# Performance work log

Measured on AMD Instinct MI355X. Metric: run time of the kernel, lower is better.

Reference implementation:

```python
"""Hybrid bidirectional encoder trunk: DEPTH layers of parallel head groups.

Each layer: RMSNorm -> one combined input projection whose columns are split among
three head groups (A: grouped-query attention with per-head RMS-normalised q/k and
2-D axial rotary over the token grid; B: multi-head latent attention with low-rank
compressed q/kv and a decoupled axial-rotary key shared across heads; C: differential
attention with learned lambda and symmetric ALiBi) -> concatenation over head groups
-> one output projection -> residual add; then RMSNorm -> gated MLP with a centred
depthwise width-3 convolution between up-projection and activation -> residual add.
A final RMSNorm closes the trunk.

Input  x: (BATCH, SEQ, D_MODEL) float32; per-layer weights stacked on a leading DEPTH axis.
Output   : (BATCH, SEQ, D_MODEL).
"""
import math
import jax, jax.numpy as jnp
from jax import lax
import numpy as np

D_MODEL = 1024
BATCH = 8
SEQ = 4096
DEPTH = 2

GRID_W = 64
Q_BLOCK = 128
HEAD_DIM = 64
N_HEADS_A = 8
N_KV_A = 2
N_HEADS_B = 4
MLA_Q_RANK = 192
MLA_KV_RANK = 128
MLA_NOPE = 64
MLA_ROPE = 32
MLA_V = 64
N_HEADS_C = 4
DIFF_QK = 32
DIFF_V = 64
D_FF = 2816
CONV_W = 3
ROPE_BASE = 10000.0
EPS = 1e-6
A_WIDTH = N_HEADS_A * HEAD_DIM + 2 * N_KV_A * HEAD_DIM
B_WIDTH = MLA_Q_RANK + MLA_KV_RANK + MLA_ROPE
C_WIDTH = 2 * N_HEADS_C * 2 * DIFF_QK + N_HEADS_C * DIFF_V
IN_WIDTH = A_WIDTH + B_WIDTH + C_WIDTH
MIX_WIDTH = N_HEADS_A * HEAD_DIM + N_HEADS_B * MLA_V + N_HEADS_C * DIFF_V


def rmsnorm(x, g):
    xf = x.astype(jnp.float32)
    y = xf * lax.rsqrt(jnp.mean(xf * xf, axis=-1, keepdims=True) + EPS)
    return (y * g.astype(jnp.float32)).astype(x.dtype)


def softmax_f32(logits, scale, dtype):
    return jax.nn.softmax(logits.astype(jnp.float32) * scale, axis=-1).astype(dtype)


def axial_rope_tables(rows, cols, dim):
    nf = dim // 4
    inv = ROPE_BASE ** (-jnp.arange(nf, dtype=jnp.float32) / nf)
    ar = rows.astype(jnp.float32)[:, None] * inv
    ac = cols.astype(jnp.float32)[:, None] * inv
    return (jnp.cos(ar), jnp.sin(ar), jnp.cos(ac), jnp.sin(ac))


def _rotate(v, c, s):
    h = v.shape[-1] // 2
    v1, v2 = v[..., :h], v[..., h:]
    return jnp.concatenate([v1 * c - v2 * s, v2 * c + v1 * s], axis=-1)


def apply_axial_rope(x, tabs):
    S = x.shape[1]
    shp = (S,) + (1,) * (x.ndim - 3) + (-1,)
    cr, sr, cc, sc = [t.reshape(shp) for t in tabs]
    xf = x.astype(jnp.float32)
    half = x.shape[-1] // 2
    out = jnp.concatenate([_rotate(xf[..., :half], cr, sr), _rotate(xf[..., half:], cc, sc)], axis=-1)
    return out.astype(x.dtype)


def to_blocks(x):
    B, S = x.shape[:2]
    return jnp.moveaxis(x.reshape((B, S // Q_BLOCK, Q_BLOCK) + x.shape[2:]), 1, 0)


def from_blocks(o):
    nb, B, blk = o.shape[:3]
    return jnp.moveaxis(o, 0, 1).reshape((B, nb * blk) + o.shape[3:])


def gqa_axial_mixer(qa, ka, va, q_gain, k_gain, tabs):
    B, S, _ = qa.shape
    G = N_HEADS_A // N_KV_A
    q = apply_axial_rope(rmsnorm(qa.reshape(B, S, N_HEADS_A, HEAD_DIM), q_gain), tabs)
    k = apply_axial_rope(rmsnorm(ka.reshape(B, S, N_KV_A, HEAD_DIM), k_gain), tabs)
    v = va.reshape(B, S, N_KV_A, HEAD_DIM)
    scale = HEAD_DIM ** -0.5

    def block(qb):
        qg = qb.reshape(qb.shape[0], Q_BLOCK, N_KV_A, G, HEAD_DIM)
        logits = jnp.einsum('bqkgd,bskd->bkgqs', qg, k)
        p = softmax_f32(logits, scale, v.dtype)
        o = jnp.einsum('bkgqs,bskd->bqkgd', p, v)
        return o.reshape(qb.shape[0], Q_BLOCK, N_HEADS_A * HEAD_DIM)

    return from_blocks(lax.map(block, to_blocks(q)))


def mla_mixer(cq, ckv, kr, q_gain, w_uq, kv_gain, w_ukv, tabs):
    B, S, _ = cq.shape
    q = (rmsnorm(cq, q_gain) @ w_uq).reshape(B, S, N_HEADS_B, MLA_NOPE + MLA_ROPE)
    qn = q[..., :MLA_NOPE]
    qr = apply_axial_rope(q[..., MLA_NOPE:], tabs)
    kv = (rmsnorm(ckv, kv_gain) @ w_ukv).reshape(B, S, N_HEADS_B, MLA_NOPE + MLA_V)
    kn, v = kv[..., :MLA_NOPE], kv[..., MLA_NOPE:]
    kr = apply_axial_rope(kr, tabs)
    scale = (MLA_NOPE + MLA_ROPE) ** -0.5

    def block(args):
        qnb, qrb = args
        logits = jnp.einsum('bqhd,bshd->bhqs', qnb, kn) + jnp.einsum('bqhr,bsr->bhqs', qrb, kr)
        p = softmax_f32(logits, scale, v.dtype)
        return jnp.einsum('bhqs,bshe->bqhe', p, v)

    o = from_blocks(lax.map(block, (to_blocks(qn), to_blocks(qr))))
    return o.reshape(B, S, N_HEADS_B * MLA_V)


def diff_alibi_mixer(qc, kc, vc, lq1, lk1, lq2, lk2, subln, lam_init, pos):
    B, S, _ = qc.shape
    q = qc.reshape(B, S, N_HEADS_C, 2, DIFF_QK)
    k = kc.reshape(B, S, N_HEADS_C, 2, DIFF_QK)
    v = vc.reshape(B, S, N_HEADS_C, DIFF_V)
    f32 = jnp.float32
    lam = (jnp.exp(jnp.sum(lq1.astype(f32) * lk1.astype(f32)))
           - jnp.exp(jnp.sum(lq2.astype(f32) * lk2.astype(f32))) + lam_init)
    slopes = 2.0 ** (-8.0 * jnp.arange(1, N_HEADS_C + 1, dtype=f32) / N_HEADS_C)
    scale = DIFF_QK ** -0.5

    def block(args):
        qb, qp = args
        logits = jnp.einsum('bqhid,bshid->bhiqs', qb, k).astype(f32) * scale
        bias = -slopes[:, None, None, None] * jnp.abs(qp[:, None] - pos[None, :])[None, None]
        p = jax.nn.softmax(logits + bias, axis=-1)
        a = (p[:, :, 0] - lam * p[:, :, 1]).astype(v.dtype)
        return jnp.einsum('bhqs,bshe->bqhe', a, v)

    o = from_blocks(lax.map(block, (to_blocks(q), pos.reshape(S // Q_BLOCK, Q_BLOCK))))
    o = rmsnorm(o, subln) * (1.0 - lam_init)
    return o.reshape(B, S, N_HEADS_C * DIFF_V)


def conv_gated_mlp(h, w_up, conv_w, conv_b, w_down):
    u = h @ w_up
    up = jnp.pad(u, ((0, 0), (1, 1), (0, 0)))
    u = up[:, :-2] * conv_w[0] + up[:, 1:-1] * conv_w[1] + up[:, 2:] * conv_w[2] + conv_b
    g, val = u[..., :D_FF], u[..., D_FF:]
    return (jax.nn.silu(g) * val) @ w_down


def setup_inputs(seed: int = 0) -> dict:
    key = jax.random.key(seed)
    ks = jax.random.split(key, 21)

    def nrm(k, shape, scale):
        return scale * jax.random.normal(k, shape, jnp.float32)

    def gain(k, shape):
        return 1.0 + 0.02 * jax.random.normal(k, shape, jnp.float32)

    L = DEPTH
    return dict(
        x=jax.random.normal(ks[0], (BATCH, SEQ, D_MODEL), jnp.float32),
        norm_attn=gain(ks[1], (L, D_MODEL)),
        w_in=nrm(ks[2], (L, D_MODEL, IN_WIDTH), D_MODEL ** -0.5),
        q_norm_a=gain(ks[3], (L, HEAD_DIM)),
        k_norm_a=gain(ks[4], (L, HEAD_DIM)),
        q_a_norm_b=gain(ks[5], (L, MLA_Q_RANK)),
        w_uq_b=nrm(ks[6], (L, MLA_Q_RANK, N_HEADS_B * (MLA_NOPE + MLA_ROPE)), MLA_Q_RANK ** -0.5),
        kv_a_norm_b=gain(ks[7], (L, MLA_KV_RANK)),
        w_ukv_b=nrm(ks[8], (L, MLA_KV_RANK, N_HEADS_B * (MLA_NOPE + MLA_V)), MLA_KV_RANK ** -0.5),
        lambda_q1_c=nrm(ks[9], (L, DIFF_QK), 0.1),
        lambda_k1_c=nrm(ks[10], (L, DIFF_QK), 0.1),
        lambda_q2_c=nrm(ks[11], (L, DIFF_QK), 0.1),
        lambda_k2_c=nrm(ks[12], (L, DIFF_QK), 0.1),
        subln_c=gain(ks[13], (L, DIFF_V)),
        w_out=nrm(ks[14], (L, MIX_WIDTH, D_MODEL), MIX_WIDTH ** -0.5),
        norm_ffn=gain(ks[15], (L, D_MODEL)),
        w_up=nrm(ks[16], (L, D_MODEL, 2 * D_FF), D_MODEL ** -0.5),
        conv_w=nrm(ks[17], (L, CONV_W, 2 * D_FF), CONV_W ** -0.5),
        conv_b=nrm(ks[18], (L, 2 * D_FF), 0.01),
        w_down=nrm(ks[19], (L, D_FF, D_MODEL), D_FF ** -0.5),
        final_norm=gain(ks[20], (D_MODEL,)),
    )


def reference(x, norm_attn, w_in, q_norm_a, k_norm_a, q_a_norm_b, w_uq_b, kv_a_norm_b, w_ukv_b,
              lambda_q1_c, lambda_k1_c, lambda_q2_c, lambda_k2_c, subln_c, w_out,
              norm_ffn, w_up, conv_w, conv_b, w_down, final_norm):
    B, S, _ = x.shape
    ROWS = S // GRID_W
    rows = jnp.repeat(jnp.arange(ROWS, dtype=jnp.int32), GRID_W)
    cols = jnp.tile(jnp.arange(GRID_W, dtype=jnp.int32), ROWS)
    tabs_a = axial_rope_tables(rows, cols, HEAD_DIM)
    tabs_b = axial_rope_tables(rows, cols, MLA_ROPE)
    pos = jnp.arange(S, dtype=jnp.float32)
    sizes = [N_HEADS_A * HEAD_DIM, N_KV_A * HEAD_DIM, N_KV_A * HEAD_DIM,
             MLA_Q_RANK, MLA_KV_RANK, MLA_ROPE,
             N_HEADS_C * 2 * DIFF_QK, N_HEADS_C * 2 * DIFF_QK, N_HEADS_C * DIFF_V]
    splits = [int(c) for c in np.cumsum(sizes)[:-1]]

    for l in range(DEPTH):
        lam_init = 0.8 - 0.6 * math.exp(-0.3 * l)
        h = rmsnorm(x, norm_attn[l])
        z = h @ w_in[l]
        qa, ka, va, cq, ckv, kr, qc, kc, vc = jnp.split(z, splits, axis=-1)
        o_a = gqa_axial_mixer(qa, ka, va, q_norm_a[l], k_norm_a[l], tabs_a)
        o_b = mla_mixer(cq, ckv, kr, q_a_norm_b[l], w_uq_b[l], kv_a_norm_b[l], w_ukv_b[l], tabs_b)
        o_c = diff_alibi_mixer(qc, kc, vc, lambda_q1_c[l], lambda_k1_c[l], lambda_q2_c[l],
                               lambda_k2_c[l], subln_c[l], lam_init, pos)
        x = x + jnp.concatenate([o_a, o_b, o_c], axis=-1) @ w_out[l]
        h = rmsnorm(x, norm_ffn[l])
        x = x + conv_gated_mlp(h, w_up[l], conv_w[l], conv_b[l], w_down[l])

    return rmsnorm(x, final_norm)
```

## Files before the change

### kernel.hip

```cpp
#include <hip/hip_runtime.h>
#include <hip/hip_cooperative_groups.h>
#include <stdint.h>
#include <math.h>
#include <stdio.h>
namespace cg = cooperative_groups;

typedef unsigned short bf16_t;
typedef short bf16x8 __attribute__((ext_vector_type(8)));
typedef short s16x4 __attribute__((ext_vector_type(4)));
typedef float f32x4 __attribute__((ext_vector_type(4)));
typedef float f32x16 __attribute__((ext_vector_type(16)));
typedef unsigned u32x4 __attribute__((ext_vector_type(4)));
typedef unsigned u32x2 __attribute__((ext_vector_type(2)));
typedef __bf16 bf2_t __attribute__((ext_vector_type(2)));
typedef float f32x2 __attribute__((ext_vector_type(2)));
#define DI __device__ __forceinline__

constexpr int M_TOK = 32768, SEQ = 4096, DM = 1024, INW = 1888, INWP = 2048, DFF = 2816, DFF2 = 5632;
constexpr float EPS = 1e-6f;
constexpr float LOG2E = 1.4426950408889634f;
constexpr int NTHR = 512, NWAVE = NTHR / 64;
constexpr int XLD = 1024 + 64, ALD = DFF + 64;

constexpr size_t SZ_WIN = (size_t)2 * INWP * XLD * 2, SZ_WUQ = (size_t)2 * 512 * 192 * 2, SZ_WUKV = (size_t)2 * 512 * 128 * 2,
                 SZ_WOUT = (size_t)2 * 1024 * XLD * 2, SZ_WUP = (size_t)2 * DFF2 * XLD * 2, SZ_WDN = (size_t)2 * 1024 * ALD * 2;
constexpr size_t OFF_WIN = 0, OFF_WUQ = OFF_WIN + SZ_WIN, OFF_WUKV = OFF_WUQ + SZ_WUQ, OFF_WOUT = OFF_WUKV + SZ_WUKV,
                 OFF_WUP = OFF_WOUT + SZ_WOUT, OFF_WDN = OFF_WUP + SZ_WUP, OFF_TAB = OFF_WDN + SZ_WDN, OFF_XB = OFF_TAB + 16384;
constexpr size_t OFF_SSX = OFF_XB + (size_t)M_TOK * XLD * 2, OFF_SSCQ = OFF_SSX + (size_t)M_TOK * 16 * 4, OFF_SSCKV = OFF_SSCQ + (size_t)M_TOK * 4 * 4,
                 OFF_BIG = OFF_SSCKV + (size_t)M_TOK * 2 * 4;
constexpr size_t OFF_QA = OFF_BIG, OFF_KA = OFF_QA + (size_t)M_TOK * 512 * 2,
                 OFF_VA = OFF_KA + (size_t)M_TOK * 128 * 2, OFF_CQ = OFF_VA + (size_t)M_TOK * 128 * 2, OFF_CKV = OFF_CQ + (size_t)M_TOK * 192 * 2,
                 OFF_QB = OFF_CKV + (size_t)M_TOK * 128 * 2, OFF_KB = OFF_QB + (size_t)M_TOK * 384 * 2, OFF_VB = OFF_KB + (size_t)M_TOK * 384 * 2,
                 OFF_QC = OFF_VB + (size_t)M_TOK * 256 * 2, OFF_KC = OFF_QC + (size_t)M_TOK * 256 * 2, OFF_VC = OFF_KC + (size_t)M_TOK * 256 * 2,
                 OFF_MIX = OFF_VC + (size_t)M_TOK * 256 * 2, OFF_END1 = OFF_MIX + (size_t)M_TOK * XLD * 2;
constexpr size_t OFF_ACT = OFF_BIG, OFF_END2 = OFF_ACT + (size_t)M_TOK * ALD * 2;
constexpr size_t OFF_BAR = ((OFF_END1 > OFF_END2 ? OFF_END1 : OFF_END2) + 255) & ~(size_t)255;
static_assert(OFF_BAR + 16384 <= (size_t)512 * 1024 * 1024, "workspace");

struct Params {
    const float *x, *norm_attn, *w_in, *qn_a, *kn_a, *qan_b, *w_uq, *kvn_b, *w_ukv, *lq1, *lk1, *lq2, *lk2, *subln, *w_out, *norm_ffn, *w_up,
        *conv_w, *conv_b, *w_down, *final_norm;
    float* out;
    unsigned char* ws;
};

DI unsigned pk2(float a, float b) { f32x2 v = {a, b}; bf2_t r = __builtin_convertvector(v, bf2_t); return __builtin_bit_cast(unsigned, r); }
DI void unpack8(u32x4 r, float* v) {
    v[0] = __uint_as_float(r.x << 16); v[1] = __uint_as_float(r.x & 0xffff0000u);
    v[2] = __uint_as_float(r.y << 16); v[3] = __uint_as_float(r.y & 0xffff0000u);
    v[4] = __uint_as_float(r.z << 16); v[5] = __uint_as_float(r.z & 0xffff0000u);
    v[6] = __uint_as_float(r.w << 16); v[7] = __uint_as_float(r.w & 0xffff0000u);
}
DI u32x4 pack8(const float* v) { u32x4 r; r.x = pk2(v[0], v[1]); r.y = pk2(v[2], v[3]); r.z = pk2(v[4], v[5]); r.w = pk2(v[6], v[7]); return r; }
DI int tid_opaque(int wv) { int t; asm volatile("v_mbcnt_lo_u32_b32 %0, -1, 0\n\tv_mbcnt_hi_u32_b32 %0, -1, %0" : "=v"(t)); return t | (wv << 6); }
DI int bid_opaque() { int b = blockIdx.x; asm volatile("" : "+s"(b)); return b; }
DI float shflx(float v, int mask, int lane) { return __int_as_float(__builtin_amdgcn_ds_bpermute((lane ^ mask) << 2, __float_as_int(v))); }
DI float wave_sum(float v, int lane) {
#pragma unroll
    for (int o = 32; o >= 1; o >>= 1) v += shflx(v, o, lane);
    return v;
}

template <bool UPPERM>
DI void prep_weight(const float* __restrict__ W, const float* __restrict__ gain, bf16_t* __restrict__ Wt, int ldw, int K, int N, int Npad, unsigned char* smem, int wv) {
    bf16_t* Ts = (bf16_t*)smem;
    const int tid = tid_opaque(wv);
    const int nkt = K / 64, ntile = (Npad / 64) * nkt;
    for (int t = bid_opaque(); t < ntile; t += gridDim.x) {
        const int n0 = (t / nkt) * 64, k0 = (t % nkt) * 64;
        int ns0 = n0;
        if (UPPERM) { const int j = n0 >> 8, r = n0 & 255; ns0 = (r < 128) ? (128 * j + r) : (DFF + 128 * j + r - 128); }
        const int kr = tid >> 4, nc = (tid & 15) * 4;
#pragma unroll
        for (int hh = 0; hh < 2; ++hh) {
            const int k = k0 + kr + 32 * hh;
            const float gk = gain ? gain[k] : 1.0f;
#pragma unroll
            for (int e = 0; e < 4; ++e) {
                const float v = (n0 + nc + e < N) ? W[(size_t)k * N + ns0 + nc + e] * gk : 0.f;
                Ts[(nc + e) * 72 + kr + 32 * hh] = (bf16_t)(pk2(v, 0.f) & 0xffffu);
            }
        }
        __syncthreads();
        { const int n = tid >> 3, kc = tid & 7; *(u32x4*)(Wt + (size_t)(n0 + n) * ldw + k0 + kc * 8) = *(const u32x4*)(Ts + n * 72 + kc * 8); }
        __syncthreads();
    }
}

DI void convert_x(const float* X, bf16_t* XB, float* SSX, int wv) {
    const int tid_ = tid_opaque(wv);
    const int lane = tid_ & 63, gw = bid_opaque() * NWAVE + (tid_ >> 6), nw = gridDim.x * NWAVE;
    for (int row = gw; row < M_TOK; row += nw) {
        const f32x4* xr = (const f32x4*)(X + (size_t)row * 1024);
        float ss = 0.f;
#pragma unroll
        for (int i = 0; i < 4; ++i) {
            const f32x4 v = xr[lane + 64 * i];
            ss += v[0] * v[0] + v[1] * v[1] + v[2] * v[2] + v[3] * v[3];
            u32x2 w; w.x = pk2(v[0], v[1]); w.y = pk2(v[2], v[3]);
            *(u32x2*)(XB + (size_t)row * XLD + (lane + 64 * i) * 4) = w;
        }
        ss = wave_sum(ss, lane);
        if (lane < 16) SSX[(size_t)row * 16 + lane] = (lane == 0) ? ss : 0.f;
    }
}
DI void final_norm(const bf16_t* XB, float* Out, const float* __restrict__ g, const float* SSX, int wv) {
    const int tid_ = tid_opaque(wv);
    const int lane = tid_ & 63, gw = bid_opaque() * NWAVE + (tid_ >> 6), nw = gridDim.x * NWAVE;
    for (int row = gw; row < M_TOK; row += nw) {
        float ss = (lane < 16) ? SSX[(size_t)row * 16 + lane] : 0.f;
        ss = wave_sum(ss, lane);
        const float rstd = rsqrtf(ss * (1.0f / 1024.0f) + EPS);
        f32x4* orow = (f32x4*)(Out + (size_t)row * 1024);
#pragma unroll
        for (int i = 0; i < 4; ++i) {
            const u32x2 w = *(const u32x2*)(XB + (size_t)row * XLD + (lane + 64 * i) * 4);
            f32x4 r; r[0] = __uint_as_float(w.x << 16); r[1] = __uint_as_float(w.x & 0xffff0000u); r[2] = __uint_as_float(w.y << 16); r[3] = __uint_as_float(w.y & 0xffff0000u);
            const f32x4 gv = ((const f32x4*)g)[lane + 64 * i];
            orow[lane + 64 * i] = r * rstd * gv;
        }
    }
}
DI float row_rstd(const float* ssx, int m) {
    const f32x4* pp = (const f32x4*)(ssx + (size_t)m * 16);
    const f32x4 a = (pp[0] + pp[1]) + (pp[2] + pp[3]);
    return rsqrtf(((a[0] + a[1]) + (a[2] + a[3])) * (1.0f / 1024.0f) + EPS);
}

constexpr int GSTR = 128, GOP = 256 * GSTR;
constexpr int SMEM_BYTES = 4 * GOP;
constexpr int SMEM_CONV = 256 * 264 * 2;
constexpr int SMEM_TOTAL = SMEM_CONV > SMEM_BYTES ? SMEM_CONV : SMEM_BYTES;

DI void gemm_mainloop(const bf16_t* __restrict__ Ab, const unsigned (&aoff)[4], const bool (&av)[4], const bf16_t* __restrict__ Bb, unsigned boff, int ldb, int nk, unsigned char* smem, f32x4 (&acc)[8][4], int tid) {
    const int lane = tid & 63, wid = tid >> 6, wr = wid >> 2, wc = wid & 3;
    const int lrow = tid >> 3, lc = tid & 7;
    u32x4 ra[4], rb[4];
#pragma unroll
    for (int i = 0; i < 8; ++i)
#pragma unroll
        for (int j = 0; j < 4; ++j) acc[i][j] = (f32x4){0.f, 0.f, 0.f, 0.f};
    const u32x4 zero4 = {0u, 0u, 0u, 0u};
#define G_LOAD(KT) { _Pragma("unroll") for (int i = 0; i < 4; ++i) { const u32x4 t_ = *(const u32x4*)((const unsigned char*)Ab + (size_t)(aoff[i] + (unsigned)((KT) * 128))); ra[i] = av[i] ? t_ : zero4; rb[i] = *(const u32x4*)((const unsigned char*)Bb + (size_t)(boff + (unsigned)(i * 128 * ldb) + (unsigned)((KT) * 128))); } }
#define G_WRITE(BUF) { int so_ = (BUF) * 2 * GOP + wboff; asm volatile("" : "+v"(so_)); unsigned char* wb_ = smem + so_; _Pragma("unroll") for (int i = 0; i < 4; ++i) { *(u32x4*)(wb_ + i * 64 * GSTR) = ra[i]; *(u32x4*)(wb_ + GOP + i * 64 * GSTR) = rb[i]; } }
    const int wboff = lrow * GSTR + ((lc ^ (lrow & 7)) << 4);
    const int foff = (lane & 15) * GSTR;
    const int fsw[2] = {(((lane >> 4)) ^ (lane & 7)) << 4, (((lane >> 4) + 4) ^ (lane & 7)) << 4};
    G_LOAD(0);
    G_WRITE(0);
    __syncthreads();
    for (int kt = 0; kt < nk; ++kt) {
        { const int kl = (kt + 1 < nk) ? kt + 1 : nk - 1; G_LOAD(kl); }
        const unsigned char* sa = smem + (kt & 1) * 2 * GOP + wr * 128 * GSTR + foff;
        const unsigned char* sb = smem + (kt & 1) * 2 * GOP + GOP + wc * 64 * GSTR + foff;
        int so_ = ((kt + 1) & 1) * 2 * GOP + wboff; asm volatile("" : "+v"(so_));
        unsigned char* wb_ = smem + so_;
#pragma unroll
        for (int kk = 0; kk < 2; ++kk) {
            bf16x8 af[8], bfr[4];
#pragma unroll
            for (int i = 0; i < 4; ++i) bfr[i] = *(const bf16x8*)(sb + i * 16 * GSTR + fsw[kk]);
#pragma unroll
            for (int i = 0; i < 8; ++i) af[i] = *(const bf16x8*)(sa + i * 16 * GSTR + fsw[kk]);
#pragma unroll
            for (int mi = 0; mi < 8; ++mi) {
#pragma unroll
                for (int ni = 0; ni < 4; ++ni) acc[mi][ni] = __builtin_amdgcn_mfma_f32_16x16x32_bf16(bfr[ni], af[mi], acc[mi][ni], 0, 0, 0);
                if (kk == 1) { if (mi < 4) *(u32x4*)(wb_ + mi * 64 * GSTR) = ra[mi]; else *(u32x4*)(wb_ + GOP + (mi - 4) * 64 * GSTR) = rb[mi - 4]; }
            }
        }
        __builtin_amdgcn_sched_group_barrier(0x008, 32, 0);
#pragma unroll
        for (int g = 0; g < 8; ++g) { __builtin_amdgcn_sched_group_barrier(0x008, 4, 0); __builtin_amdgcn_sched_group_barrier(0x200, 1, 0); }
        __syncthreads();
    }
#undef G_LOAD
#undef G_WRITE
}

template <class Epi>
DI void gemm_tile(const bf16_t* __restrict__ A, int lda, const bf16_t* __restrict__ Bt, int ldb, int K, int m0, int n0, unsigned char* smem, const Epi& epi, int wv) {
    const int tid = tid_opaque(wv), lane = tid & 63, wid = tid >> 6, wr = wid >> 2, wc = wid & 3;
    const int lrow = tid >> 3, lc = tid & 7;
    unsigned aoff[4];
    const bool av[4] = {true, true, true, true};
#pragma unroll
    for (int i = 0; i < 4; ++i) aoff[i] = (unsigned)((lrow + 64 * i) * lda + lc * 8) * 2u;
    const unsigned boff = (unsigned)(lrow * ldb + lc * 8) * 2u;
    f32x4 acc[8][4];
    gemm_mainloop(A + (size_t)m0 * lda, aoff, av, Bt + (size_t)n0 * ldb, boff, ldb, K / 64, smem, acc, tid);
    epi(acc, m0 + wr * 128, n0 + wc * 64, lane);
}

template <class Epi>
DI void gemm_phase(const bf16_t* A, int lda, const bf16_t* Bt, int ldb, int K, int Mrows, int Ncols, unsigned char* smem, const Epi& epi, int wv) {
    const int nN = Ncols / 256, nM = Mrows / 256;
    const int bid = bid_opaque(), G = gridDim.x;
    const int xcd = bid & 7, lb = bid >> 3, nlb = G >> 3, mper = nM >> 3, nloc = mper * nN;
    for (int j = lb; j < nloc; j += nlb) {
        const int g = j / (4 * nN), rem = j - g * 4 * nN;
        const int mt = xcd * mper + g * 4 + (rem & 3), nt = rem >> 2;
        gemm_tile(A, lda, Bt, ldb, K, mt * 256, nt * 256, smem, epi, wv);
    }
}

DI float dot4(f32x4 a) { return (a[0] * a[0] + a[1] * a[1]) + (a[2] * a[2] + a[3] * a[3]); }
DI void st4bf(bf16_t* dst, f32x4 v) { u32x2 w; w.x = pk2(v[0], v[1]); w.y = pk2(v[2], v[3]); *(u32x2*)dst = w; }

template <bool XIN_F32>
struct EpiResid2 {
    const float* Xin; bf16_t* XB; float* SSX;
    DI void operator()(const f32x4 (&acc)[8][4], int mb, int nb, int lane) const {
        const int q = lane >> 4;
#pragma unroll
        for (int mi = 0; mi < 8; ++mi) {
            const int m = mb + mi * 16 + (lane & 15);
            float ss = 0.f;
#pragma unroll
            for (int ni = 0; ni < 4; ++ni) {
                const int col = nb + ni * 16 + q * 4;
                bf16_t* xb = XB + (size_t)m * XLD + col;
                f32x4 r;
                if (XIN_F32) r = *(const f32x4*)(Xin + (size_t)m * 1024 + col);
                else { const u32x2 w = *(const u32x2*)xb; r[0] = __uint_as_float(w.x << 16); r[1] = __uint_as_float(w.x & 0xffff0000u); r[2] = __uint_as_float(w.y << 16); r[3] = __uint_as_float(w.y & 0xffff0000u); }
                r += acc[mi][ni];
                st4bf(xb, r);
                ss += dot4(r);
            }
            ss += shflx(ss, 16, lane); ss += shflx(ss, 32, lane);
            if (q == 0) SSX[(size_t)m * 16 + (nb >> 6)] = ss;
        }
    }
};

struct EpiInProj {
    const float *ssx, *tab, *gq, *gk;
    bf16_t *QA, *KA, *VA, *CQ, *CKV, *KB, *QC, *KC, *VC;
    float *sscq, *ssckv;
    DI void operator()(const f32x4 (&acc)[8][4], int mb, int nb, int lane) const {
        const int q = lane >> 4, ml = lane & 15;
        const float qsA = 0.125f * LOG2E, qsC = 0.17677669529663687f * LOG2E;
        if (nb < 640) {
            const bool isq = nb < 512;
            const int head = isq ? (nb >> 6) : ((nb - 512) >> 6);
            const float* g = isq ? gq : gk;
            f32x4 gv[4];
#pragma unroll
            for (int ni = 0; ni < 4; ++ni) gv[ni] = *(const f32x4*)(g + ni * 16 + q * 4);
#pragma unroll
            for (int mi = 0; mi < 8; ++mi) {
                const int m = mb + mi * 16 + ml, b = m >> 12, s = m & 4095;
                const float rs = row_rstd(ssx, m);
                f32x4 v[4];
                float ss = 0.f;
#pragma unroll
                for (int ni = 0; ni < 4; ++ni) { v[ni] = acc[mi][ni] * rs; ss += dot4(v[ni]); }
                ss += shflx(ss, 16, lane); ss += shflx(ss, 32, lane);
                const float r2 = rsqrtf(ss * (1.0f / 64.0f) + EPS);
#pragma unroll
                for (int ni = 0; ni < 4; ++ni) v[ni] = v[ni] * r2 * gv[ni];
                const float* tr = tab + (s >> 6) * 16 + q * 4;
                const float* tq = tab + (s & 63) * 16 + q * 4;
                const f32x4 c0 = *(const f32x4*)tr, s0 = *(const f32x4*)(tr + 1024), c1 = *(const f32x4*)tq, s1 = *(const f32x4*)(tq + 1024);
                f32x4 o0 = v[0] * c0 - v[1] * s0, o1 = v[1] * c0 + v[0] * s0, o2 = v[2] * c1 - v[3] * s1, o3 = v[3] * c1 + v[2] * s1;
                bf16_t* dst;
                if (isq) { o0 *= qsA; o1 *= qsA; o2 *= qsA; o3 *= qsA; dst = QA + ((size_t)(b * 8 + head) * SEQ + s) * 64 + q * 4; }
                else dst = KA + ((size_t)(b * 2 + head) * SEQ + s) * 64 + q * 4;
                st4bf(dst, o0); st4bf(dst + 16, o1); st4bf(dst + 32, o2); st4bf(dst + 48, o3);
            }
        } else if (nb < 768) {
            const int head = (nb - 640) >> 6;
#pragma unroll
            for (int mi = 0; mi < 8; ++mi) {
                const int m = mb + mi * 16 + ml, b = m >> 12, s = m & 4095;
                const float rs = row_rstd(ssx, m);
                bf16_t* dst = VA + ((size_t)(b * 2 + head) * SEQ + s) * 64 + q * 4;
#pragma unroll
                for (int ni = 0; ni < 4; ++ni) st4bf(dst + ni * 16, acc[mi][ni] * rs);
            }
        } else {
            const bool sq = nb < 1088;
#pragma unroll
            for (int mi = 0; mi < 8; ++mi) {
                const int m = mb + mi * 16 + ml, b = m >> 12, s = m & 4095;
                const float rs = row_rstd(ssx, m);
                float ss = 0.f;
#pragma unroll
                for (int ni = 0; ni < 4; ++ni) {
                    const int n16 = nb + ni * 16;
                    f32x4 v = acc[mi][ni] * rs;
                    if (n16 < 960) { st4bf(CQ + (size_t)m * 192 + (n16 - 768) + q * 4, v); ss += dot4(v); }
                    else if (n16 < 1088) { st4bf(CKV + (size_t)m * 128 + (n16 - 960) + q * 4, v); ss += dot4(v); }
                    else if (n16 < 1120) {
                        f32x4 pr;
#pragma unroll
                        for (int i = 0; i < 4; ++i) pr[i] = shflx(v[i], 32, lane);
                        const int pos = (n16 >= 1104) ? (s & 63) : (s >> 6);
                        const float* tc = tab + 2048 + pos * 8 + (q & 1) * 4;
                        const f32x4 c = *(const f32x4*)tc, sn = *(const f32x4*)(tc + 512);
                        const f32x4 o = (q < 2) ? (v * c - pr * sn) : (v * c + pr * sn);
#pragma unroll
                        for (int hh = 0; hh < 4; ++hh) st4bf(KB + ((size_t)(b * 4 + hh) * SEQ + s) * 96 + 64 + (n16 - 1088) + q * 4, o);
                    } else if (n16 < 1376) { const int c = n16 - 1120 + q * 4; st4bf(QC + ((size_t)(b * 4 + (c >> 6)) * SEQ + s) * 64 + (c & 63), v * qsC); }
                    else if (n16 < 1632) { const int c = n16 - 1376 + q * 4; st4bf(KC + ((size_t)(b * 4 + (c >> 6)) * SEQ + s) * 64 + (c & 63), v); }
                    else if (n16 < 1888) { const int c = n16 - 1632 + q * 4; st4bf(VC + ((size_t)(b * 4 + (c >> 6)) * SEQ + s) * 64 + (c & 63), v); }
                }
                if (sq) {
                    ss += shflx(ss, 16, lane); ss += shflx(ss, 32, lane);
                    if (q == 0) { if (nb < 960) sscq[(size_t)m * 4 + ((nb - 768) >> 6)] = ss; else ssckv[(size_t)m * 2 + ((nb - 960) >> 6)] = ss; }
                }
            }
        }
    }
};
struct EpiMlaQ {
    bf16_t* QB; const float* tab; const float* sscq; float qscale;
    DI void operator()(const f32x4 (&acc)[8][4], int mb, int nb, int lane) const {
#pragma unroll
        for (int mi = 0; mi < 8; ++mi) {
            const int m = mb + mi * 16 + (lane & 15), q = lane >> 4, b = m >> 12, s = m & 4095;
            const f32x4 sp = *(const f32x4*)(sscq + (size_t)m * 4);
            const float rs = rsqrtf((sp[0] + sp[1] + sp[2]) * (1.0f / 192.0f) + EPS) * qscale;
#pragma unroll
            for (int ni = 0; ni < 4; ++ni) {
                const int nt = nb + ni * 16;
                if (nt >= 384) continue;
                const int head = nt / 96, dt = nt - head * 96;
                f32x4 v = acc[mi][ni] * rs;
                f32x4 pr;
#pragma unroll
                for (int i = 0; i < 4; ++i) pr[i] = shflx(v[i], 32, lane);
                if (dt >= 64) {
                    const int pos = (dt >= 80) ? (s & 63) : (s >> 6);
                    const float* tc = tab + 2048 + pos * 8 + (q & 1) * 4;
                    const f32x4 c = *(const f32x4*)tc, sn = *(const f32x4*)(tc + 512);
                    v = (q < 2) ? (v * c - pr * sn) : (v * c + pr * sn);
                }
                st4bf(QB + ((size_t)(b * 4 + head) * SEQ + s) * 96 + dt + q * 4, v);
            }
        }
    }
};
struct EpiMlaKV {
    bf16_t* KB; bf16_t* VB; const float* ssckv;
    DI void operator()(const f32x4 (&acc)[8][4], int mb, int nb, int lane) const {
#pragma unroll
        for (int mi = 0; mi < 8; ++mi) {
            const int m = mb + mi * 16 + (lane & 15), b = m >> 12, s = m & 4095;
            const f32x2 sp = *(const f32x2*)(ssckv + (size_t)m * 2);
            const float rs = rsqrtf((sp[0] + sp[1]) * (1.0f / 128.0f) + EPS);
#pragma unroll
            for (int ni = 0; ni < 4; ++ni) {
                const int n = nb + ni * 16 + (lane >> 4) * 4;
                const int head = n >> 7, d = n & 127;
                const size_t rowi = (size_t)(b * 4 + head) * SEQ + s;
                if (d < 64) st4bf(KB + rowi * 96 + d, acc[mi][ni] * rs);
                else st4bf(VB + rowi * 64 + (d - 64), acc[mi][ni] * rs);
            }
        }
    }
};

DI void up_conv_tile(const bf16_t* __restrict__ XB, const bf16_t* __restrict__ Wt, const float* __restrict__ ssx, const float* __restrict__ cw, const float* __restrict__ cb,
                     bf16_t* __restrict__ ACT, int b, int jt, int nt, unsigned char* smem, int wv) {
    const int tid = tid_opaque(wv), lane = tid & 63, wid = tid >> 6, wr = wid >> 2, wc = wid & 3;
    const int lrow = tid >> 3, lc = tid & 7;
    const int tbase = jt * 254 - 1;
    unsigned aoff[4];
    bool av[4];
#pragma unroll
    for (int i = 0; i < 4; ++i) {
        const int tl = tbase + lrow + 64 * i;
        av[i] = (unsigned)tl < 4096u;
        const int tc = tl < 0 ? 0 : (tl > 4095 ? 4095 : tl);
        aoff[i] = (unsigned)(tc * XLD + lc * 8) * 2u;
    }
    const unsigned boff = (unsigned)(lrow * XLD + lc * 8) * 2u;
    f32x4 acc[8][4];
    gemm_mainloop(XB + (size_t)b * SEQ * XLD, aoff, av, Wt + (size_t)nt * 256 * XLD, boff, XLD, 16, smem, acc, tid);
    bf16_t* T = (bf16_t*)smem;
    constexpr int TLD = 264;
    {
        const int q = lane >> 4, ml = lane & 15;
#pragma unroll
        for (int mi = 0; mi < 8; ++mi) {
            const int il = wr * 128 + mi * 16 + ml, tl = tbase + il;
            const int tc = tl < 0 ? 0 : (tl > 4095 ? 4095 : tl);
            const float rs = row_rstd(ssx, b * SEQ + tc);
#pragma unroll
            for (int ni = 0; ni < 4; ++ni) st4bf(T + il * TLD + wc * 64 + ni * 16 + q * 4, acc[mi][ni] * rs);
        }
    }
    __syncthreads();
    {
        const int cq = tid & 31, rg = tid >> 5, ch = nt * 128 + cq * 4;
        const f32x4 wg0 = *(const f32x4*)(cw + ch), wg1 = *(const f32x4*)(cw + DFF2 + ch), wg2 = *(const f32x4*)(cw + 2 * DFF2 + ch), bg = *(const f32x4*)(cb + ch);
        const f32x4 wv0 = *(const f32x4*)(cw + DFF + ch), wv1 = *(const f32x4*)(cw + DFF2 + DFF + ch), wv2 = *(const f32x4*)(cw + 2 * DFF2 + DFF + ch), bv = *(const f32x4*)(cb + DFF + ch);
#define LD4(R, C) ({ const u32x2 w_ = *(const u32x2*)(T + (R) * TLD + (C)); f32x4 r_; r_[0] = __uint_as_float(w_.x << 16); r_[1] = __uint_as_float(w_.x & 0xffff0000u); r_[2] = __uint_as_float(w_.y << 16); r_[3] = __uint_as_float(w_.y & 0xffff0000u); r_; })
        const int r0 = rg * 16, rm = r0 > 0 ? r0 - 1 : 0;
        f32x4 gm = LD4(rm, cq * 4), vm = LD4(rm, 128 + cq * 4);
        f32x4 g0 = LD4(r0, cq * 4), v0 = LD4(r0, 128 + cq * 4);
#pragma unroll
        for (int rr = 0; rr < 16; ++rr) {
            const int r = r0 + rr, rp = r < 255 ? r + 1 : 255;
            const f32x4 gp = LD4(rp, cq * 4), vp = LD4(rp, 128 + cq * 4);
            const f32x4 gg = wg0 * gm + wg1 * g0 + wg2 * gp + bg;
            const f32x4 vv = wv0 * vm + wv1 * v0 + wv2 * vp + bv;
            f32x4 o;
#pragma unroll
            for (int e = 0; e < 4; ++e) o[e] = gg[e] * __builtin_amdgcn_rcpf(1.0f + __builtin_amdgcn_exp2f(-LOG2E * gg[e])) * vv[e];
            const int tl = tbase + r;
            if (r >= 1 && r <= 254 && tl <= 4095) st4bf(ACT + ((size_t)b * SEQ + tl) * ALD + ch, o);
            gm = g0; g0 = gp; vm = v0; v0 = vp;
        }
#undef LD4
    }
    __syncthreads();
}
DI void up_conv_phase(const bf16_t* XB, const bf16_t* Wt, const float* ssx, const float* cw, const float* cb, bf16_t* ACT, unsigned char* smem, int wv) {
    constexpr int NT = DFF / 128, MT = 17;
    const int bid = bid_opaque(), G = gridDim.x;
    const int xcd = bid & 7, lb = bid >> 3, nlb = G >> 3, nloc = MT * NT, full = (MT / 4) * 4 * NT, gs = MT - (MT / 4) * 4;
    for (int j = lb; j < nloc; j += nlb) {
        int jt, nt;
        if (j < full) { const int g = j / (4 * NT), rem = j - g * 4 * NT; jt = g * 4 + (rem & 3); nt = rem >> 2; }
        else { const int j2 = j - full; jt = (MT / 4) * 4 + j2 % gs; nt = j2 / gs; }
        up_conv_tile(XB, Wt, ssx, cw, cb, ACT, xcd, jt, nt, smem, wv);
    }
}

constexpr int ATT_STAGE = 64 * 208 + 8192;

template <int DQK, bool DIFF>
DI void attn_tile(const unsigned char* cur, int kt, f32x16 (&O)[DIFF ? 2 : 1][2], float (&mrun)[DIFF ? 2 : 1], float (&lsum)[DIFF ? 2 : 1], const bf16x8 (&qf)[DIFF ? 2 : 1][DIFF ? 2 : DQK / 16],
               int kfo, int vfo0, int vfo1, float qpos, float slope2, int h) {
    constexpr int NQT = DIFF ? 2 : 1, KS = DIFF ? 2 : DQK / 16, KSTR = DQK * 2 + 16;
        bf16x8 kfr[2][KS], vfr[2][2][2];
#pragma unroll
        for (int kh = 0; kh < 2; ++kh)
#pragma unroll
            for (int ks = 0; ks < KS; ++ks) kfr[kh][ks] = *(const bf16x8*)(cur + kfo + kh * 32 * KSTR + (ks * 16) * 2);
        if (!DIFF) {
#pragma unroll
            for (int kh = 0; kh < 2; ++kh)
#pragma unroll
                for (int s2 = 0; s2 < 2; ++s2)
#pragma unroll
                    for (int d = 0; d < 2; ++d) {
                        const unsigned char* va = cur + (d ? vfo1 : vfo0) + (kh * 32 + 16 * s2) * 128;
                        const s16x4 lo = __builtin_amdgcn_ds_read_tr16_b64_v4i16((__attribute__((address_space(3))) s16x4*)(va));
                        const s16x4 hi = __builtin_amdgcn_ds_read_tr16_b64_v4i16((__attribute__((address_space(3))) s16x4*)(va + 8 * 128));
                        vfr[kh][s2][d] = __builtin_shufflevector(lo, hi, 0, 1, 2, 3, 4, 5, 6, 7);
                    }
        }
        __builtin_amdgcn_sched_barrier(0);
#pragma unroll
        for (int qt = 0; qt < NQT; ++qt) {
            bf16x8 pf[2][2];
            f32x16 S[2];
#pragma unroll
            for (int kh = 0; kh < 2; ++kh) {
#pragma unroll
                for (int i = 0; i < 16; ++i) S[kh][i] = 0.f;
#pragma unroll
                for (int ks = 0; ks < KS; ++ks) S[kh] = __builtin_amdgcn_mfma_f32_32x32x16_bf16(kfr[kh][ks], qf[qt][ks], S[kh], 0, 0, 0);
            }
            if (DIFF && qt == 0) {
#pragma unroll
                for (int kh = 0; kh < 2; ++kh)
#pragma unroll
                    for (int ks = 0; ks < KS; ++ks) kfr[kh][ks] = *(const bf16x8*)(cur + kfo + kh * 32 * KSTR + (32 + ks * 16) * 2);
            }
            if (DIFF) {
                const float d0 = qpos - (float)(kt * 64 + 4 * h);
#pragma unroll
                for (int kh = 0; kh < 2; ++kh)
#pragma unroll
                    for (int i = 0; i < 16; ++i) S[kh][i] -= slope2 * fabsf(d0 - (float)(kh * 32 + (i & 3) + 8 * (i >> 2)));
            }
            float mx = __builtin_elementwise_maximum(S[0][0], S[1][0]);
#pragma unroll
            for (int i = 1; i < 16; ++i) mx = __builtin_elementwise_maximum(mx, __builtin_elementwise_maximum(S[0][i], S[1][i]));
            { const auto sw = __builtin_amdgcn_permlane32_swap(__float_as_uint(mx), __float_as_uint(mx), false, false); mx = __builtin_elementwise_maximum(__uint_as_float(sw[0]), __uint_as_float(sw[1])); }
            const float rel = mx - mrun[qt];
            const bool need = (rel > 8.0f) || (kt == 0 && rel < -8.0f);
            if (__builtin_amdgcn_ballot_w64(need) != 0ull) {
                const float delta = need ? rel : 0.f;
                const float alpha = (kt == 0) ? 1.0f : __builtin_amdgcn_exp2f(-delta);
                mrun[qt] += delta;
                lsum[qt] *= alpha;
#pragma unroll
                for (int d = 0; d < 2; ++d)
#pragma unroll
                    for (int i = 0; i < 16; ++i) O[qt][d][i] *= alpha;
            }
            float ps = 0.f;
            if (__builtin_amdgcn_ballot_w64(mrun[qt] != 0.f) != 0ull) {
#pragma unroll
                for (int kh = 0; kh < 2; ++kh)
#pragma unroll
                    for (int i = 0; i < 16; ++i) { const float pv = __builtin_amdgcn_exp2f(S[kh][i] - mrun[qt]); S[kh][i] = pv; ps += pv; }
            } else {
#pragma unroll
                for (int kh = 0; kh < 2; ++kh)
#pragma unroll
                    for (int i = 0; i < 16; ++i) { const float pv = __builtin_amdgcn_exp2f(S[kh][i]); S[kh][i] = pv; ps += pv; }
            }
            lsum[qt] += ps;
#pragma unroll
            for (int kh = 0; kh < 2; ++kh)
#pragma unroll
                for (int s2 = 0; s2 < 2; ++s2) {
                    u32x4 w;
                    w.x = pk2(S[kh][8 * s2 + 0], S[kh][8 * s2 + 1]); w.y = pk2(S[kh][8 * s2 + 2], S[kh][8 * s2 + 3]);
                    w.z = pk2(S[kh][8 * s2 + 4], S[kh][8 * s2 + 5]); w.w = pk2(S[kh][8 * s2 + 6], S[kh][8 * s2 + 7]);
                    pf[kh][s2] = __builtin_bit_cast(bf16x8, w);
                }
#pragma unroll
            for (int kh = 0; kh < 2; ++kh)
#pragma unroll
                for (int s2 = 0; s2 < 2; ++s2)
#pragma unroll
                    for (int d = 0; d < 2; ++d) {
                        if (DIFF) {
                            const unsigned char* va = cur + (d ? vfo1 : vfo0) + (kh * 32 + 16 * s2) * 128;
                            const s16x4 lo = __builtin_amdgcn_ds_read_tr16_b64_v4i16((__attribute__((address_space(3))) s16x4*)(va));
                            const s16x4 hi = __builtin_amdgcn_ds_read_tr16_b64_v4i16((__attribute__((address_space(3))) s16x4*)(va + 8 * 128));
                            vfr[kh][s2][d] = __builtin_shufflevector(lo, hi, 0, 1, 2, 3, 4, 5, 6, 7);
                        }
                        O[qt][d] = __builtin_amdgcn_mfma_f32_32x32x16_bf16(vfr[kh][s2][d], pf[kh][s2], O[qt][d], 0, 0, 0);
                    }
            if (DIFF) __builtin_amdgcn_sched_barrier(0);
        }
}

template <int DQK, bool DIFF>
DI void attn_unit(const bf16_t* __restrict__ Qg, const bf16_t* __restrict__ Kg, const bf16_t* __restrict__ Vg, int q0, bf16_t* __restrict__ outp,
                  float slope2, float lam, float outmul, const float* __restrict__ subln, unsigned char* smem, int wv) {
    constexpr int NQT = DIFF ? 2 : 1, KS = DIFF ? 2 : DQK / 16, KSTR = DQK * 2 + 16, CPR = DQK / 8, KCH = (64 * CPR + NTHR - 1) / NTHR, KBYTES = 64 * 208;
    const int tid = tid_opaque(wv), lane = tid & 63, wid = tid >> 6, r = lane & 31, h = lane >> 5;
    const int qrow = q0 + wid * 32 + r;
    bf16x8 qf[NQT][KS];
#pragma unroll
    for (int qt = 0; qt < NQT; ++qt)
#pragma unroll
        for (int ks = 0; ks < KS; ++ks) qf[qt][ks] = *(const bf16x8*)(Qg + (size_t)qrow * DQK + qt * 32 + ks * 16 + h * 8);
    f32x16 O[NQT][2];
    float mrun[NQT], lsum[NQT];
#pragma unroll
    for (int qt = 0; qt < NQT; ++qt) {
        mrun[qt] = 0.f; lsum[qt] = 0.f;
#pragma unroll
        for (int d = 0; d < 2; ++d)
#pragma unroll
            for (int i = 0; i < 16; ++i) O[qt][d][i] = 0.f;
    }
    int koff[KCH], voff;
    bool kval[KCH];
#pragma unroll
    for (int i = 0; i < KCH; ++i) { const int id = tid + NTHR * i, key = id / CPR, c = id % CPR; koff[i] = key * KSTR + c * 16; kval[i] = id < 64 * CPR; }
    { const int key = tid >> 3, c = tid & 7; voff = KBYTES + key * 128 + ((c ^ (((key >> 1) & 1) << 2)) * 16); }
    u32x4 rk[KCH], rv;
#pragma unroll
    for (int i = 0; i < KCH; ++i) if (kval[i]) rk[i] = *(const u32x4*)(Kg + (size_t)(tid + NTHR * i) * 8);
    rv = *(const u32x4*)(Vg + (size_t)tid * 8);
#pragma unroll
    for (int i = 0; i < KCH; ++i) if (kval[i]) *(u32x4*)(smem + koff[i]) = rk[i];
    *(u32x4*)(smem + voff) = rv;
    __syncthreads();
    const int kfo = r * KSTR + h * 16;
    const int qq = (lane >> 2) & 3;
    const int colb0 = ((qq >> 1) & 1) * 64 + 32 * ((lane >> 4) & 1) + 8 * (lane & 3);
    const int vfo0 = KBYTES + (4 * h + qq) * 128 + colb0, vfo1 = KBYTES + (4 * h + qq) * 128 + (colb0 ^ 64);
    const float qpos = (float)qrow;

    u32x4 rk2[KCH], rv2;
#define AT_LOAD(RK, RV, T) { const int tn_ = (T) < SEQ / 64 ? (T) : SEQ / 64 - 1; _Pragma("unroll") for (int i = 0; i < KCH; ++i) RK[i] = *(const u32x4*)(Kg + (size_t)tn_ * 64 * DQK + (size_t)(kval[i] ? tid + NTHR * i : tid) * 8);     RV = *(const u32x4*)(Vg + (size_t)tn_ * 64 * 64 + (size_t)tid * 8); }
#define AT_WRITE(RK, RV, SO) { _Pragma("unroll") for (int i = 0; i < KCH; ++i) if (kval[i]) *(u32x4*)(smem + (SO) + koff[i]) = RK[i]; *(u32x4*)(smem + (SO) + voff) = RV; }
    AT_LOAD(rk2, rv2, 1);
    for (int kt = 0; kt < SEQ / 64; kt += 2) {
        AT_LOAD(rk, rv, kt + 2);
        attn_tile<DQK, DIFF>(smem, kt, O, mrun, lsum, qf, kfo, vfo0, vfo1, qpos, slope2, h);
        AT_WRITE(rk2, rv2, ATT_STAGE);
        __syncthreads();
        AT_LOAD(rk2, rv2, kt + 3);
        attn_tile<DQK, DIFF>(smem + ATT_STAGE, kt + 1, O, mrun, lsum, qf, kfo, vfo0, vfo1, qpos, slope2, h);
        AT_WRITE(rk, rv, 0);
        __syncthreads();
    }
#undef AT_LOAD
#undef AT_WRITE
    const int tid2 = tid_opaque(wv), lane2 = tid2 & 63;
    const int h2 = lane2 >> 5;
    float inv[NQT];
#pragma unroll
    for (int qt = 0; qt < NQT; ++qt) { const float lt = lsum[qt] + shflx(lsum[qt], 32, lane2); inv[qt] = 1.0f / lt; }
    float o[2][16];
    if (DIFF) {
        float ss = 0.f;
#pragma unroll
        for (int d = 0; d < 2; ++d)
#pragma unroll
            for (int i = 0; i < 16; ++i) { const float x = O[0][d][i] * inv[0] - lam * (O[NQT - 1][d][i] * inv[NQT - 1]); o[d][i] = x; ss += x * x; }
        ss += shflx(ss, 32, lane2);
        const float rstd = rsqrtf(ss * (1.0f / 64.0f) + EPS) * outmul;
#pragma unroll
        for (int d = 0; d < 2; ++d)
#pragma unroll
            for (int i = 0; i < 16; ++i) o[d][i] *= rstd * subln[d * 32 + (i & 3) + 8 * (i >> 2) + 4 * h2];
    } else {
#pragma unroll
        for (int d = 0; d < 2; ++d)
#pragma unroll
            for (int i = 0; i < 16; ++i) o[d][i] = O[0][d][i] * inv[0];
    }
    const int qrow2 = q0 + (lane2 & 31) + ((tid2 >> 6) << 5);
    bf16_t* orow = outp + (size_t)qrow2 * XLD;
#pragma unroll
    for (int d = 0; d < 2; ++d)
#pragma unroll
        for (int g = 0; g < 4; ++g) {
            u32x2 w; w.x = pk2(o[d][4 * g], o[d][4 * g + 1]); w.y = pk2(o[d][4 * g + 2], o[d][4 * g + 3]);
            *(u32x2*)(orow + d * 32 + 8 * g + 4 * h2) = w;
        }
}

DI void attn_phase(const Params& p, int layer, float lam_init, float outmul, unsigned char* smem, int wv) {
    unsigned char* ws = p.ws;
    const bf16_t *QA = (const bf16_t*)(ws + OFF_QA), *KA = (const bf16_t*)(ws + OFF_KA), *VA = (const bf16_t*)(ws + OFF_VA), *QB = (const bf16_t*)(ws + OFF_QB),
                 *KB = (const bf16_t*)(ws + OFF_KB), *VB = (const bf16_t*)(ws + OFF_VB), *QC = (const bf16_t*)(ws + OFF_QC), *KC = (const bf16_t*)(ws + OFF_KC),
                 *VC = (const bf16_t*)(ws + OFF_VC);
    bf16_t* MIX = (bf16_t*)(ws + OFF_MIX);
    float s1 = 0.f, s2 = 0.f;
    for (int j = 0; j < 32; ++j) { s1 += p.lq1[layer * 32 + j] * p.lk1[layer * 32 + j]; s2 += p.lq2[layer * 32 + j] * p.lk2[layer * 32 + j]; }
    const float lam = __int_as_float(__builtin_amdgcn_readfirstlane(__float_as_int(expf(s1) - expf(s2) + lam_init)));
    for (int v = bid_opaque(); v < 2048; v += gridDim.x) {
        const int base = v & ~255, i = v & 255, j = i >> 3;
        const int u = base + ((i & 7) * 2 + (j >> 4)) * 16 + (j & 15);
        if (u < 512) {
            const int qb = u & 15, hh = (u >> 4) & 3, b = u >> 6;
            const size_t ro = (size_t)(b * 4 + hh) * SEQ * 64;
            const float slope2 = __int_as_float(__builtin_amdgcn_readfirstlane(__float_as_int(exp2f(-2.0f * (float)(hh + 1)) * LOG2E)));
            attn_unit<64, true>(QC + ro, KC + ro, VC + ro, qb * 256, MIX + (size_t)b * SEQ * XLD + 768 + hh * 64, slope2, lam, outmul,
                                p.subln + layer * 64, smem, wv);
        } else if (u < 1024) {
            const int w = u - 512, qb = w & 15, hh = (w >> 4) & 3, b = w >> 6;
            const size_t rq = (size_t)(b * 4 + hh) * SEQ;
            attn_unit<96, false>(QB + rq * 96, KB + rq * 96, VB + rq * 64, qb * 256, MIX + (size_t)b * SEQ * XLD + 512 + hh * 64, 0.f, 0.f, 0.f, nullptr, smem, wv);
        } else {
            const int w = u - 1024, qb = w & 15, hh = (w >> 4) & 7, b = w >> 7;
            const size_t rq = (size_t)(b * 8 + hh) * SEQ, rk = (size_t)(b * 2 + (hh >> 2)) * SEQ;
            attn_unit<64, false>(QA + rq * 64, KA + rk * 64, VA + rk * 64, qb * 256, MIX + (size_t)b * SEQ * XLD + hh * 64, 0.f, 0.f, 0.f, nullptr, smem, wv);
        }
    }
}

#define GB_XCNT(j) (64 * (j))
#define GB_XSUB(j) (1024 + 64 * (j))
#define GB_XGEN(j) (2048 + 64 * (j))
#define GB_TOP 3072
#define GB_TOPGEN 3136
constexpr int GB_WORDS = 3200;
DI unsigned gb_ld(unsigned* p) { return __hip_atomic_load(p, __ATOMIC_RELAXED, __HIP_MEMORY_SCOPE_AGENT); }
DI unsigned gb_add(unsigned* p) { return __hip_atomic_fetch_add(p, 1u, __ATOMIC_RELAXED, __HIP_MEMORY_SCOPE_AGENT); }
DI unsigned gb_xcc() { return (unsigned)__builtin_amdgcn_s_getreg((3 << 11) | 20) & 0xFu; }
#define GB_SPIN(cond) { unsigned sp_ = 0; while (cond) { __builtin_amdgcn_s_sleep(1); if (++sp_ > (1u << 24)) break; } }
DI void grid_bar(unsigned* bar, unsigned x, unsigned nloc, unsigned nx, unsigned& ep, int wv) {
    asm volatile("s_waitcnt vmcnt(0)" ::: "memory");
    __syncthreads();
    asm volatile("" : "+s"(nloc), "+s"(nx), "+s"(x));
    unsigned epl = ep; asm volatile("" : "+s"(epl));
    if (tid_opaque(wv) == 0) {
        const unsigned old = gb_add(&bar[GB_XSUB(x)]);
        if (old + 1u == (epl + 1u) * nloc) {
            __builtin_amdgcn_fence(__ATOMIC_RELEASE, "agent");
            asm volatile("s_waitcnt vmcnt(0)" ::: "memory");
            const unsigned og = gb_add(&bar[GB_TOP]);
            if (og + 1u == (epl + 1u) * nx) gb_add(&bar[GB_TOPGEN]);
            else GB_SPIN(gb_ld(&bar[GB_TOPGEN]) == epl);
            __builtin_amdgcn_fence(__ATOMIC_ACQUIRE, "agent");
            gb_add(&bar[GB_XGEN(x)]);
            asm volatile("s_waitcnt vmcnt(0)" ::: "memory");
        } else {
            GB_SPIN(gb_ld(&bar[GB_XGEN(x)]) == epl);
            __builtin_amdgcn_fence(__ATOMIC_ACQUIRE, "agent");
            asm volatile("s_waitcnt vmcnt(0)" ::: "memory");
        }
    }
    ep += 1u;
    __syncthreads();
}

__global__ void __launch_bounds__(NTHR, 2) mega(Params p) {
    extern __shared__ __attribute__((aligned(16))) unsigned char smem[];
    cg::grid_group grid = cg::this_grid();
    unsigned char* ws = p.ws;
    const int gtid = blockIdx.x * NTHR + threadIdx.x, gthreads = gridDim.x * NTHR;
    const int wv = __builtin_amdgcn_readfirstlane((int)(threadIdx.x >> 6));
    bf16_t* XB = (bf16_t*)(ws + OFF_XB);
    float* SSX = (float*)(ws + OFF_SSX);
    float* tab = (float*)(ws + OFF_TAB);

    unsigned* bar = (unsigned*)(ws + OFF_BAR);
    const unsigned myx = gb_xcc();
    if (threadIdx.x == 0) gb_add(&bar[GB_XCNT(myx)]);
    for (int l = 0; l < 2; ++l) {
        prep_weight<false>(p.w_in + (size_t)l * 1024 * INW, p.norm_attn + l * 1024, (bf16_t*)(ws + OFF_WIN) + (size_t)l * INWP * XLD, XLD, 1024, INW, INWP, smem, wv);
        prep_weight<false>(p.w_uq + (size_t)l * 192 * 384, p.qan_b + l * 192, (bf16_t*)(ws + OFF_WUQ) + (size_t)l * 512 * 192, 192, 192, 384, 512, smem, wv);
        prep_weight<false>(p.w_ukv + (size_t)l * 128 * 512, p.kvn_b + l * 128, (bf16_t*)(ws + OFF_WUKV) + (size_t)l * 512 * 128, 128, 128, 512, 512, smem, wv);
        prep_weight<false>(p.w_out + (size_t)l * 1024 * 1024, nullptr, (bf16_t*)(ws + OFF_WOUT) + (size_t)l * 1024 * XLD, XLD, 1024, 1024, 1024, smem, wv);
        prep_weight<true>(p.w_up + (size_t)l * 1024 * DFF2, p.norm_ffn + l * 1024, (bf16_t*)(ws + OFF_WUP) + (size_t)l * DFF2 * XLD, XLD, 1024, DFF2, DFF2, smem, wv);
        prep_weight<false>(p.w_down + (size_t)l * DFF * 1024, nullptr, (bf16_t*)(ws + OFF_WDN) + (size_t)l * 1024 * ALD, ALD, DFF, 1024, 1024, smem, wv);
    }
    for (int idx = gtid; idx < 1024 + 512; idx += gthreads) {
        if (idx < 1024) { const int pos = idx >> 4, f = idx & 15; const float ang = (float)pos * powf(10000.0f, -(float)f / 16.0f); tab[idx] = cosf(ang); tab[1024 + idx] = sinf(ang); }
        else { const int k = idx - 1024, pos = k >> 3, f = k & 7; const float ang = (float)pos * powf(10000.0f, -(float)f / 8.0f); tab[2048 + k] = cosf(ang); tab[2560 + k] = sinf(ang); }
    }
    convert_x(p.x, XB, SSX, wv);
    grid.sync();

    unsigned nloc = 1u, nx = 0u, ep = 0u;
    for (unsigned j = 0; j < 16; ++j) { const unsigned c = gb_ld(&bar[GB_XCNT(j)]); nx += (c > 0u) ? 1u : 0u; nloc = (j == myx) ? c : nloc; }
    nloc = __builtin_amdgcn_readfirstlane(nloc > 0u ? nloc : 1u); nx = __builtin_amdgcn_readfirstlane(nx > 0u ? nx : 1u);
    for (int l = 0; l < 2; ++l) {
        const float lam_init = __int_as_float(__builtin_amdgcn_readfirstlane(__float_as_int((l == 0) ? 0.2f : 0.35550906759096984f)));
        gemm_phase(XB, XLD, (const bf16_t*)(ws + OFF_WIN) + (size_t)l * INWP * XLD, XLD, 1024, M_TOK, INWP, smem,
                   EpiInProj{SSX, tab, p.qn_a + l * 64, p.kn_a + l * 64, (bf16_t*)(ws + OFF_QA), (bf16_t*)(ws + OFF_KA), (bf16_t*)(ws + OFF_VA), (bf16_t*)(ws + OFF_CQ),
                             (bf16_t*)(ws + OFF_CKV), (bf16_t*)(ws + OFF_KB), (bf16_t*)(ws + OFF_QC), (bf16_t*)(ws + OFF_KC), (bf16_t*)(ws + OFF_VC),
                             (float*)(ws + OFF_SSCQ), (float*)(ws + OFF_SSCKV)}, wv);
        grid_bar(bar, myx, nloc, nx, ep, wv);
        gemm_phase((const bf16_t*)(ws + OFF_CQ), 192, (const bf16_t*)(ws + OFF_WUQ) + (size_t)l * 512 * 192, 192, 192, M_TOK, 512, smem,
                   EpiMlaQ{(bf16_t*)(ws + OFF_QB), tab, (const float*)(ws + OFF_SSCQ), 0.10206207261596575f * LOG2E}, wv);
        gemm_phase((const bf16_t*)(ws + OFF_CKV), 128, (const bf16_t*)(ws + OFF_WUKV) + (size_t)l * 512 * 128, 128, 128, M_TOK, 512, smem,
                   EpiMlaKV{(bf16_t*)(ws + OFF_KB), (bf16_t*)(ws + OFF_VB), (const float*)(ws + OFF_SSCKV)}, wv);
        grid_bar(bar, myx, nloc, nx, ep, wv);
        attn_phase(p, l, lam_init, __int_as_float(__builtin_amdgcn_readfirstlane(__float_as_int((l == 0) ? 0.8f : 0.64449093240903016f))), smem, wv);
        grid_bar(bar, myx, nloc, nx, ep, wv);
        if (l == 0) gemm_phase((const bf16_t*)(ws + OFF_MIX), XLD, (const bf16_t*)(ws + OFF_WOUT) + (size_t)l * 1024 * XLD, XLD, 1024, M_TOK, 1024, smem, EpiResid2<true>{p.x, XB, SSX}, wv);
        else gemm_phase((const bf16_t*)(ws + OFF_MIX), XLD, (const bf16_t*)(ws + OFF_WOUT) + (size_t)l * 1024 * XLD, XLD, 1024, M_TOK, 1024, smem, EpiResid2<false>{nullptr, XB, SSX}, wv);
        grid_bar(bar, myx, nloc, nx, ep, wv);
        up_conv_phase(XB, (const bf16_t*)(ws + OFF_WUP) + (size_t)l * DFF2 * XLD, SSX, p.conv_w + (size_t)l * 3 * DFF2, p.conv_b + (size_t)l * DFF2, (bf16_t*)(ws + OFF_ACT), smem, wv);
        grid_bar(bar, myx, nloc, nx, ep, wv);
        gemm_phase((const bf16_t*)(ws + OFF_ACT), ALD, (const bf16_t*)(ws + OFF_WDN) + (size_t)l * 1024 * ALD, ALD, DFF, M_TOK, 1024, smem, EpiResid2<false>{nullptr, XB, SSX}, wv);
        grid_bar(bar, myx, nloc, nx, ep, wv);
    }
    final_norm(XB, p.out, p.final_norm, SSX, wv);
}

extern "C" void kernel_launch(void* const* d_in, const int* in_sizes, int n_in, void* d_out, int out_size, void* d_ws, size_t ws_size, hipStream_t stream) {
    static int grid_blocks = 0;
    if (!grid_blocks) {
        int dev = 0, cus = 0, per_cu = 0;
        hipGetDevice(&dev);
        hipDeviceGetAttribute(&cus, hipDeviceAttributeMultiprocessorCount, dev);
        hipFuncSetAttribute((const void*)mega, hipFuncAttributeMaxDynamicSharedMemorySize, SMEM_TOTAL);
        hipOccupancyMaxActiveBlocksPerMultiprocessor(&per_cu, mega, NTHR, SMEM_TOTAL);
        if (per_cu > 1) per_cu = 1;
        if (per_cu < 1) per_cu = 1;
        grid_blocks = (cus * per_cu) & ~7;
    }
    Params p{};
    const float** pp = (const float**)&p;
    for (int i = 0; i < 21; ++i) pp[i] = (const float*)d_in[i];
    p.out = (float*)d_out;
    p.ws = (unsigned char*)d_ws;
    hipMemsetAsync((unsigned char*)d_ws + OFF_BAR, 0, GB_WORDS * 4, stream);
    void* args[] = {&p};
    hipError_t e = hipLaunchCooperativeKernel((void*)mega, dim3(grid_blocks), dim3(NTHR), args, SMEM_TOTAL, stream);
    if (e != hipSuccess) fprintf(stderr, "cooperative launch failed: %s (grid %d)\n", hipGetErrorString(e), grid_blocks);
}
```

Measured before the change: 4.392 ms.

## Use direct global-to-LDS loads in GEMM, widen GQA query tiles, batch row ops

The GEMM mainloop now uses global_load_lds DMA with swizzled global offsets and a zero line for padded rows, replacing the register-staged LDS writes. It also adds setprio and a new schedule-group pattern. The GQA attention path processes 64 query rows per wave (512-row units), which halves K/V reloads per head. The diff also reorders diff-attention KV tile traversal, widens the M-tile grouping from 4 to 8, batches rows in convert/final-norm, hoists rstd and residual loads in the epilogues, and vectorises weight prep. These changes raise register pressure and depend on the DMA path and zero line being correct.

```diff
diff --git a/kernel.hip b/kernel.hip
--- a/kernel.hip
+++ b/kernel.hip
@@ -71,6 +71,17 @@
         int ns0 = n0;
         if (UPPERM) { const int j = n0 >> 8, r = n0 & 255; ns0 = (r < 128) ? (128 * j + r) : (DFF + 128 * j + r - 128); }
         const int kr = tid >> 4, nc = (tid & 15) * 4;
+        if (n0 + 64 <= N) {
+            f32x4 v4[2];
+#pragma unroll
+            for (int hh = 0; hh < 2; ++hh) v4[hh] = *(const f32x4*)(W + (size_t)(k0 + kr + 32 * hh) * N + ns0 + nc);
+#pragma unroll
+            for (int hh = 0; hh < 2; ++hh) {
+                const float gk = gain ? gain[k0 + kr + 32 * hh] : 1.0f;
+#pragma unroll
+                for (int e = 0; e < 4; ++e) Ts[(nc + e) * 72 + kr + 32 * hh] = (bf16_t)(pk2(v4[hh][e] * gk, 0.f) & 0xffffu);
+            }
+        } else {
 #pragma unroll
         for (int hh = 0; hh < 2; ++hh) {
             const int k = k0 + kr + 32 * hh;
@@ -81,6 +92,7 @@
                 Ts[(nc + e) * 72 + kr + 32 * hh] = (bf16_t)(pk2(v, 0.f) & 0xffffu);
             }
         }
+        }
         __syncthreads();
         { const int n = tid >> 3, kc = tid & 7; *(u32x4*)(Wt + (size_t)(n0 + n) * ldw + k0 + kc * 8) = *(const u32x4*)(Ts + n * 72 + kc * 8); }
         __syncthreads();
@@ -90,34 +102,62 @@
 DI void convert_x(const float* X, bf16_t* XB, float* SSX, int wv) {
     const int tid_ = tid_opaque(wv);
     const int lane = tid_ & 63, gw = bid_opaque() * NWAVE + (tid_ >> 6), nw = gridDim.x * NWAVE;
-    for (int row = gw; row < M_TOK; row += nw) {
-        const f32x4* xr = (const f32x4*)(X + (size_t)row * 1024);
-        float ss = 0.f;
-#pragma unroll
-        for (int i = 0; i < 4; ++i) {
-            const f32x4 v = xr[lane + 64 * i];
-            ss += v[0] * v[0] + v[1] * v[1] + v[2] * v[2] + v[3] * v[3];
-            u32x2 w; w.x = pk2(v[0], v[1]); w.y = pk2(v[2], v[3]);
-            *(u32x2*)(XB + (size_t)row * XLD + (lane + 64 * i) * 4) = w;
-        }
-        ss = wave_sum(ss, lane);
-        if (lane < 16) SSX[(size_t)row * 16 + lane] = (lane == 0) ? ss : 0.f;
+    constexpr int RB = 4;
+    for (int row0 = gw; row0 < M_TOK; row0 += RB * nw) {
+        f32x4 v[RB][4];
+#pragma unroll
+        for (int rr = 0; rr < RB; ++rr) {
+            const int row = row0 + rr * nw;
+            const f32x4* xr = (const f32x4*)(X + (size_t)(row < M_TOK ? row : row0) * 1024);
+#pragma unroll
+            for (int i = 0; i < 4; ++i) v[rr][i] = xr[lane + 64 * i];
+        }
+#pragma unroll
+        for (int rr = 0; rr < RB; ++rr) {
+            const int row = row0 + rr * nw;
+            if (row < M_TOK) {
+                float ss = 0.f;
+#pragma unroll
+                for (int i = 0; i < 4; ++i) {
+                    const f32x4 t = v[rr][i];
+                    ss += t[0] * t[0] + t[1] * t[1] + t[2] * t[2] + t[3] * t[3];
+                    u32x2 w; w.x = pk2(t[0], t[1]); w.y = pk2(t[2], t[3]);
+                    *(u32x2*)(XB + (size_t)row * XLD + (lane + 64 * i) * 4) = w;
+                }
+                ss = wave_sum(ss, lane);
+                if (lane < 16) SSX[(size_t)row * 16 + lane] = (lane == 0) ? ss : 0.f;
+            }
+        }
     }
 }
 DI void final_norm(const bf16_t* XB, float* Out, const float* __restrict__ g, const float* SSX, int wv) {
     const int tid_ = tid_opaque(wv);
     const int lane = tid_ & 63, gw = bid_opaque() * NWAVE + (tid_ >> 6), nw = gridDim.x * NWAVE;
-    for (int row = gw; row < M_TOK; row += nw) {
-        float ss = (lane < 16) ? SSX[(size_t)row * 16 + lane] : 0.f;
-        ss = wave_sum(ss, lane);
-        const float rstd = rsqrtf(ss * (1.0f / 1024.0f) + EPS);
-        f32x4* orow = (f32x4*)(Out + (size_t)row * 1024);
-#pragma unroll
-        for (int i = 0; i < 4; ++i) {
-            const u32x2 w = *(const u32x2*)(XB + (size_t)row * XLD + (lane + 64 * i) * 4);
-            f32x4 r; r[0] = __uint_as_float(w.x << 16); r[1] = __uint_as_float(w.x & 0xffff0000u); r[2] = __uint_as_float(w.y << 16); r[3] = __uint_as_float(w.y & 0xffff0000u);
-            const f32x4 gv = ((const f32x4*)g)[lane + 64 * i];
-            orow[lane + 64 * i] = r * rstd * gv;
+    constexpr int RB = 4;
+    f32x4 gv[4];
+#pragma unroll
+    for (int i = 0; i < 4; ++i) gv[i] = ((const f32x4*)g)[lane + 64 * i];
+    for (int row0 = gw; row0 < M_TOK; row0 += RB * nw) {
+        float ssv[RB]; u32x2 w[RB][4];
+#pragma unroll
+        for (int rr = 0; rr < RB; ++rr) {
+            const int row = (row0 + rr * nw < M_TOK) ? row0 + rr * nw : row0;
+            ssv[rr] = (lane < 16) ? SSX[(size_t)row * 16 + lane] : 0.f;
+#pragma unroll
+            for (int i = 0; i < 4; ++i) w[rr][i] = *(const u32x2*)(XB + (size_t)row * XLD + (lane + 64 * i) * 4);
+        }
+#pragma unroll
+        for (int rr = 0; rr < RB; ++rr) {
+            const int row = row0 + rr * nw;
+            if (row < M_TOK) {
+                const float rstd = rsqrtf(wave_sum(ssv[rr], lane) * (1.0f / 1024.0f) + EPS);
+                f32x4* orow = (f32x4*)(Out + (size_t)row * 1024);
+#pragma unroll
+                for (int i = 0; i < 4; ++i) {
+                    f32x4 r; r[0] = __uint_as_float(w[rr][i].x << 16); r[1] = __uint_as_float(w[rr][i].x & 0xffff0000u); r[2] = __uint_as_float(w[rr][i].y << 16); r[3] = __uint_as_float(w[rr][i].y & 0xffff0000u);
+                    orow[lane + 64 * i] = r * rstd * gv[i];
+                }
+            }
         }
     }
 }
@@ -132,29 +172,25 @@
 constexpr int SMEM_CONV = 256 * 264 * 2;
 constexpr int SMEM_TOTAL = SMEM_CONV > SMEM_BYTES ? SMEM_CONV : SMEM_BYTES;
 
-DI void gemm_mainloop(const bf16_t* __restrict__ Ab, const unsigned (&aoff)[4], const bool (&av)[4], const bf16_t* __restrict__ Bb, unsigned boff, int ldb, int nk, unsigned char* smem, f32x4 (&acc)[8][4], int tid) {
+DI void gemm_mainloop(const bf16_t* __restrict__ Ab, const unsigned (&aoff)[4], const bool (&av)[4], const bf16_t* __restrict__ Bb, unsigned boff, int ldb, int nk, unsigned char* smem, f32x4 (&acc)[8][4], int tid,
+                      const unsigned char* zline) {
     const int lane = tid & 63, wid = tid >> 6, wr = wid >> 2, wc = wid & 3;
-    const int lrow = tid >> 3, lc = tid & 7;
-    u32x4 ra[4], rb[4];
 #pragma unroll
     for (int i = 0; i < 8; ++i)
 #pragma unroll
         for (int j = 0; j < 4; ++j) acc[i][j] = (f32x4){0.f, 0.f, 0.f, 0.f};
-    const u32x4 zero4 = {0u, 0u, 0u, 0u};
-#define G_LOAD(KT) { _Pragma("unroll") for (int i = 0; i < 4; ++i) { const u32x4 t_ = *(const u32x4*)((const unsigned char*)Ab + (size_t)(aoff[i] + (unsigned)((KT) * 128))); ra[i] = av[i] ? t_ : zero4; rb[i] = *(const u32x4*)((const unsigned char*)Bb + (size_t)(boff + (unsigned)(i * 128 * ldb) + (unsigned)((KT) * 128))); } }
-#define G_WRITE(BUF) { int so_ = (BUF) * 2 * GOP + wboff; asm volatile("" : "+v"(so_)); unsigned char* wb_ = smem + so_; _Pragma("unroll") for (int i = 0; i < 4; ++i) { *(u32x4*)(wb_ + i * 64 * GSTR) = ra[i]; *(u32x4*)(wb_ + GOP + i * 64 * GSTR) = rb[i]; } }
-    const int wboff = lrow * GSTR + ((lc ^ (lrow & 7)) << 4);
+#define G_DMA(KT, BUF) { _Pragma("unroll") for (int i = 0; i < 4; ++i) { \
+        const unsigned char* ga_ = av[i] ? ((const unsigned char*)Ab + (size_t)(aoff[i] + (unsigned)((KT) * 128))) : zline; \
+        __builtin_amdgcn_global_load_lds((const unsigned*)ga_, (unsigned*)(smem + (BUF) * 2 * GOP + i * 8192 + tid * 16), 16, 0, 0); \
+        __builtin_amdgcn_global_load_lds((const unsigned*)((const unsigned char*)Bb + (size_t)(boff + (unsigned)(i * 128 * ldb) + (unsigned)((KT) * 128))), (unsigned*)(smem + (BUF) * 2 * GOP + GOP + i * 8192 + tid * 16), 16, 0, 0); } }
     const int foff = (lane & 15) * GSTR;
     const int fsw[2] = {(((lane >> 4)) ^ (lane & 7)) << 4, (((lane >> 4) + 4) ^ (lane & 7)) << 4};
-    G_LOAD(0);
-    G_WRITE(0);
+    G_DMA(0, 0);
     __syncthreads();
     for (int kt = 0; kt < nk; ++kt) {
-        { const int kl = (kt + 1 < nk) ? kt + 1 : nk - 1; G_LOAD(kl); }
+        { const int kl = (kt + 1 < nk) ? kt + 1 : nk - 1; G_DMA(kl, (kt + 1) & 1); }
         const unsigned char* sa = smem + (kt & 1) * 2 * GOP + wr * 128 * GSTR + foff;
         const unsigned char* sb = smem + (kt & 1) * 2 * GOP + GOP + wc * 64 * GSTR + foff;
-        int so_ = ((kt + 1) & 1) * 2 * GOP + wboff; asm volatile("" : "+v"(so_));
-        unsigned char* wb_ = smem + so_;
 #pragma unroll
         for (int kk = 0; kk < 2; ++kk) {
             bf16x8 af[8], bfr[4];
@@ -162,20 +198,20 @@
             for (int i = 0; i < 4; ++i) bfr[i] = *(const bf16x8*)(sb + i * 16 * GSTR + fsw[kk]);
 #pragma unroll
             for (int i = 0; i < 8; ++i) af[i] = *(const bf16x8*)(sa + i * 16 * GSTR + fsw[kk]);
-#pragma unroll
-            for (int mi = 0; mi < 8; ++mi) {
+            if (kk == 0) __builtin_amdgcn_s_setprio(1);
+#pragma unroll
+            for (int mi = 0; mi < 8; ++mi)
 #pragma unroll
                 for (int ni = 0; ni < 4; ++ni) acc[mi][ni] = __builtin_amdgcn_mfma_f32_16x16x32_bf16(bfr[ni], af[mi], acc[mi][ni], 0, 0, 0);
-                if (kk == 1) { if (mi < 4) *(u32x4*)(wb_ + mi * 64 * GSTR) = ra[mi]; else *(u32x4*)(wb_ + GOP + (mi - 4) * 64 * GSTR) = rb[mi - 4]; }
-            }
-        }
-        __builtin_amdgcn_sched_group_barrier(0x008, 32, 0);
-#pragma unroll
-        for (int g = 0; g < 8; ++g) { __builtin_amdgcn_sched_group_barrier(0x008, 4, 0); __builtin_amdgcn_sched_group_barrier(0x200, 1, 0); }
+        }
+        __builtin_amdgcn_sched_group_barrier(0x100, 12, 0);
+#pragma unroll
+        for (int g = 0; g < 12; ++g) { __builtin_amdgcn_sched_group_barrier(0x008, 2, 0); __builtin_amdgcn_sched_group_barrier(0x100, 1, 0); }
+        __builtin_amdgcn_sched_group_barrier(0x008, 40, 0);
+        __builtin_amdgcn_s_setprio(0);
         __syncthreads();
     }
-#undef G_LOAD
-#undef G_WRITE
+#undef G_DMA
 }
 
 template <class Epi>
@@ -185,10 +221,10 @@
     unsigned aoff[4];
     const bool av[4] = {true, true, true, true};
 #pragma unroll
-    for (int i = 0; i < 4; ++i) aoff[i] = (unsigned)((lrow + 64 * i) * lda + lc * 8) * 2u;
-    const unsigned boff = (unsigned)(lrow * ldb + lc * 8) * 2u;
+    for (int i = 0; i < 4; ++i) aoff[i] = (unsigned)((lrow + 64 * i) * lda + (lc ^ (lrow & 7)) * 8) * 2u;
+    const unsigned boff = (unsigned)(lrow * ldb + (lc ^ (lrow & 7)) * 8) * 2u;
     f32x4 acc[8][4];
-    gemm_mainloop(A + (size_t)m0 * lda, aoff, av, Bt + (size_t)n0 * ldb, boff, ldb, K / 64, smem, acc, tid);
+    gemm_mainloop(A + (size_t)m0 * lda, aoff, av, Bt + (size_t)n0 * ldb, boff, ldb, K / 64, smem, acc, tid, nullptr);
     epi(acc, m0 + wr * 128, n0 + wc * 64, lane);
 }
 
@@ -198,8 +234,8 @@
     const int bid = bid_opaque(), G = gridDim.x;
     const int xcd = bid & 7, lb = bid >> 3, nlb = G >> 3, mper = nM >> 3, nloc = mper * nN;
     for (int j = lb; j < nloc; j += nlb) {
-        const int g = j / (4 * nN), rem = j - g * 4 * nN;
-        const int mt = xcd * mper + g * 4 + (rem & 3), nt = rem >> 2;
+        const int g = j / (8 * nN), rem = j - g * 8 * nN;
+        const int mt = xcd * mper + g * 8 + (rem & 7), nt = rem >> 3;
         gemm_tile(A, lda, Bt, ldb, K, mt * 256, nt * 256, smem, epi, wv);
     }
 }
@@ -212,6 +248,13 @@
     const float* Xin; bf16_t* XB; float* SSX;
     DI void operator()(const f32x4 (&acc)[8][4], int mb, int nb, int lane) const {
         const int q = lane >> 4;
+        u32x2 xin[XIN_F32 ? 1 : 8][4];
+        if (!XIN_F32) {
+#pragma unroll
+            for (int mi = 0; mi < 8; ++mi)
+#pragma unroll
+                for (int ni = 0; ni < 4; ++ni) xin[mi][ni] = *(const u32x2*)(XB + (size_t)(mb + mi * 16 + (lane & 15)) * XLD + nb + ni * 16 + q * 4);
+        }
 #pragma unroll
         for (int mi = 0; mi < 8; ++mi) {
             const int m = mb + mi * 16 + (lane & 15);
@@ -222,7 +265,7 @@
                 bf16_t* xb = XB + (size_t)m * XLD + col;
                 f32x4 r;
                 if (XIN_F32) r = *(const f32x4*)(Xin + (size_t)m * 1024 + col);
-                else { const u32x2 w = *(const u32x2*)xb; r[0] = __uint_as_float(w.x << 16); r[1] = __uint_as_float(w.x & 0xffff0000u); r[2] = __uint_as_float(w.y << 16); r[3] = __uint_as_float(w.y & 0xffff0000u); }
+                else { const u32x2 w = xin[XIN_F32 ? 0 : mi][ni]; r[0] = __uint_as_float(w.x << 16); r[1] = __uint_as_float(w.x & 0xffff0000u); r[2] = __uint_as_float(w.y << 16); r[3] = __uint_as_float(w.y & 0xffff0000u); }
                 r += acc[mi][ni];
                 st4bf(xb, r);
                 ss += dot4(r);
@@ -240,6 +283,9 @@
     DI void operator()(const f32x4 (&acc)[8][4], int mb, int nb, int lane) const {
         const int q = lane >> 4, ml = lane & 15;
         const float qsA = 0.125f * LOG2E, qsC = 0.17677669529663687f * LOG2E;
+        float rsv[8];
+#pragma unroll
+        for (int mi = 0; mi < 8; ++mi) rsv[mi] = row_rstd(ssx, mb + mi * 16 + ml);
         if (nb < 640) {
             const bool isq = nb < 512;
             const int head = isq ? (nb >> 6) : ((nb - 512) >> 6);
@@ -250,7 +296,7 @@
 #pragma unroll
             for (int mi = 0; mi < 8; ++mi) {
                 const int m = mb + mi * 16 + ml, b = m >> 12, s = m & 4095;
-                const float rs = row_rstd(ssx, m);
+                const float rs = rsv[mi];
                 f32x4 v[4];
                 float ss = 0.f;
 #pragma unroll
@@ -273,7 +319,7 @@
 #pragma unroll
             for (int mi = 0; mi < 8; ++mi) {
                 const int m = mb + mi * 16 + ml, b = m >> 12, s = m & 4095;
-                const float rs = row_rstd(ssx, m);
+                const float rs = rsv[mi];
                 bf16_t* dst = VA + ((size_t)(b * 2 + head) * SEQ + s) * 64 + q * 4;
 #pragma unroll
                 for (int ni = 0; ni < 4; ++ni) st4bf(dst + ni * 16, acc[mi][ni] * rs);
@@ -283,7 +329,7 @@
 #pragma unroll
             for (int mi = 0; mi < 8; ++mi) {
                 const int m = mb + mi * 16 + ml, b = m >> 12, s = m & 4095;
-                const float rs = row_rstd(ssx, m);
+                const float rs = rsv[mi];
                 float ss = 0.f;
 #pragma unroll
                 for (int ni = 0; ni < 4; ++ni) {
@@ -362,7 +408,7 @@
 };
 
 DI void up_conv_tile(const bf16_t* __restrict__ XB, const bf16_t* __restrict__ Wt, const float* __restrict__ ssx, const float* __restrict__ cw, const float* __restrict__ cb,
-                     bf16_t* __restrict__ ACT, int b, int jt, int nt, unsigned char* smem, int wv) {
+                     bf16_t* __restrict__ ACT, int b, int jt, int nt, unsigned char* smem, int wv, const unsigned char* zline) {
     const int tid = tid_opaque(wv), lane = tid & 63, wid = tid >> 6, wr = wid >> 2, wc = wid & 3;
     const int lrow = tid >> 3, lc = tid & 7;
     const int tbase = jt * 254 - 1;
@@ -373,20 +419,22 @@
         const int tl = tbase + lrow + 64 * i;
         av[i] = (unsigned)tl < 4096u;
         const int tc = tl < 0 ? 0 : (tl > 4095 ? 4095 : tl);
-        aoff[i] = (unsigned)(tc * XLD + lc * 8) * 2u;
-    }
-    const unsigned boff = (unsigned)(lrow * XLD + lc * 8) * 2u;
+        aoff[i] = (unsigned)(tc * XLD + (lc ^ (lrow & 7)) * 8) * 2u;
+    }
+    const unsigned boff = (unsigned)(lrow * XLD + (lc ^ (lrow & 7)) * 8) * 2u;
     f32x4 acc[8][4];
-    gemm_mainloop(XB + (size_t)b * SEQ * XLD, aoff, av, Wt + (size_t)nt * 256 * XLD, boff, XLD, 16, smem, acc, tid);
+    gemm_mainloop(XB + (size_t)b * SEQ * XLD, aoff, av, Wt + (size_t)nt * 256 * XLD, boff, XLD, 16, smem, acc, tid, zline);
     bf16_t* T = (bf16_t*)smem;
     constexpr int TLD = 264;
     {
         const int q = lane >> 4, ml = lane & 15;
+        float rsv[8];
+#pragma unroll
+        for (int mi = 0; mi < 8; ++mi) { const int tl = tbase + wr * 128 + mi * 16 + ml; const int tc = tl < 0 ? 0 : (tl > 4095 ? 4095 : tl); rsv[mi] = row_rstd(ssx, b * SEQ + tc); }
 #pragma unroll
         for (int mi = 0; mi < 8; ++mi) {
-            const int il = wr * 128 + mi * 16 + ml, tl = tbase + il;
-            const int tc = tl < 0 ? 0 : (tl > 4095 ? 4095 : tl);
-            const float rs = row_rstd(ssx, b * SEQ + tc);
+            const int il = wr * 128 + mi * 16 + ml;
+            const float rs = rsv[mi];
 #pragma unroll
             for (int ni = 0; ni < 4; ++ni) st4bf(T + il * TLD + wc * 64 + ni * 16 + q * 4, acc[mi][ni] * rs);
         }
@@ -417,30 +465,31 @@
     }
     __syncthreads();
 }
-DI void up_conv_phase(const bf16_t* XB, const bf16_t* Wt, const float* ssx, const float* cw, const float* cb, bf16_t* ACT, unsigned char* smem, int wv) {
+DI void up_conv_phase(const bf16_t* XB, const bf16_t* Wt, const float* ssx, const float* cw, const float* cb, bf16_t* ACT, unsigned char* smem, int wv, const unsigned char* zline) {
     constexpr int NT = DFF / 128, MT = 17;
     const int bid = bid_opaque(), G = gridDim.x;
-    const int xcd = bid & 7, lb = bid >> 3, nlb = G >> 3, nloc = MT * NT, full = (MT / 4) * 4 * NT, gs = MT - (MT / 4) * 4;
+    const int xcd = bid & 7, lb = bid >> 3, nlb = G >> 3, nloc = MT * NT, full = (MT / 8) * 8 * NT, gs = MT - (MT / 8) * 8;
     for (int j = lb; j < nloc; j += nlb) {
         int jt, nt;
-        if (j < full) { const int g = j / (4 * NT), rem = j - g * 4 * NT; jt = g * 4 + (rem & 3); nt = rem >> 2; }
-        else { const int j2 = j - full; jt = (MT / 4) * 4 + j2 % gs; nt = j2 / gs; }
-        up_conv_tile(XB, Wt, ssx, cw, cb, ACT, xcd, jt, nt, smem, wv);
+        if (j < full) { const int g = j / (8 * NT), rem = j - g * 8 * NT; jt = g * 8 + (rem & 7); nt = rem >> 3; }
+        else { const int j2 = j - full; jt = (MT / 8) * 8 + j2 % gs; nt = j2 / gs; }
+        up_conv_tile(XB, Wt, ssx, cw, cb, ACT, xcd, jt, nt, smem, wv, zline);
     }
 }
 
 constexpr int ATT_STAGE = 64 * 208 + 8192;
 
-template <int DQK, bool DIFF>
-DI void attn_tile(const unsigned char* cur, int kt, f32x16 (&O)[DIFF ? 2 : 1][2], float (&mrun)[DIFF ? 2 : 1], float (&lsum)[DIFF ? 2 : 1], const bf16x8 (&qf)[DIFF ? 2 : 1][DIFF ? 2 : DQK / 16],
+template <int DQK, int MODE>
+DI void attn_tile(const unsigned char* cur, int kt, bool first, f32x16 (&O)[MODE ? 2 : 1][2], float (&mrun)[MODE ? 2 : 1], float (&lsum)[MODE ? 2 : 1], const bf16x8 (&qf)[MODE ? 2 : 1][MODE == 1 ? 2 : DQK / 16],
                int kfo, int vfo0, int vfo1, float qpos, float slope2, int h) {
-    constexpr int NQT = DIFF ? 2 : 1, KS = DIFF ? 2 : DQK / 16, KSTR = DQK * 2 + 16;
+    constexpr bool DIFF = (MODE == 1);
+    constexpr int NQT = MODE ? 2 : 1, KS = DIFF ? 2 : DQK / 16, KSTR = DQK * 2 + 16;
         bf16x8 kfr[2][KS], vfr[2][2][2];
 #pragma unroll
         for (int kh = 0; kh < 2; ++kh)
 #pragma unroll
             for (int ks = 0; ks < KS; ++ks) kfr[kh][ks] = *(const bf16x8*)(cur + kfo + kh * 32 * KSTR + (ks * 16) * 2);
-        if (!DIFF) {
+        if (MODE == 0) {
 #pragma unroll
             for (int kh = 0; kh < 2; ++kh)
 #pragma unroll
@@ -471,23 +520,43 @@
 #pragma unroll
                     for (int ks = 0; ks < KS; ++ks) kfr[kh][ks] = *(const bf16x8*)(cur + kfo + kh * 32 * KSTR + (32 + ks * 16) * 2);
             }
+            float kd = 0.f;
             if (DIFF) {
                 const float d0 = qpos - (float)(kt * 64 + 4 * h);
-#pragma unroll
-                for (int kh = 0; kh < 2; ++kh)
-#pragma unroll
-                    for (int i = 0; i < 16; ++i) S[kh][i] -= slope2 * fabsf(d0 - (float)(kh * 32 + (i & 3) + 8 * (i >> 2)));
+                const unsigned long long bl = __builtin_amdgcn_ballot_w64(d0 >= 59.0f), br = __builtin_amdgcn_ballot_w64(d0 <= 0.0f);
+                if (bl == ~0ull) {
+                    kd = slope2 * d0;
+#pragma unroll
+                    for (int kh = 0; kh < 2; ++kh)
+#pragma unroll
+                        for (int i = 0; i < 16; ++i) S[kh][i] = S[kh][i] + slope2 * (float)(kh * 32 + (i & 3) + 8 * (i >> 2));
+                } else if (br == ~0ull) {
+                    kd = -slope2 * d0;
+#pragma unroll
+                    for (int kh = 0; kh < 2; ++kh)
+#pragma unroll
+                        for (int i = 0; i < 16; ++i) S[kh][i] = S[kh][i] - slope2 * (float)(kh * 32 + (i & 3) + 8 * (i >> 2));
+                } else {
+#pragma unroll
+                    for (int kh = 0; kh < 2; ++kh)
+#pragma unroll
+                        for (int i = 0; i < 16; ++i) S[kh][i] -= slope2 * fabsf(d0 - (float)(kh * 32 + (i & 3) + 8 * (i >> 2)));
+                }
             }
             float mx = __builtin_elementwise_maximum(S[0][0], S[1][0]);
 #pragma unroll
             for (int i = 1; i < 16; ++i) mx = __builtin_elementwise_maximum(mx, __builtin_elementwise_maximum(S[0][i], S[1][i]));
+            mx -= kd;
             { const auto sw = __builtin_amdgcn_permlane32_swap(__float_as_uint(mx), __float_as_uint(mx), false, false); mx = __builtin_elementwise_maximum(__uint_as_float(sw[0]), __uint_as_float(sw[1])); }
+            float mref = mrun[qt] + kd;
             const float rel = mx - mrun[qt];
-            const bool need = (rel > 8.0f) || (kt == 0 && rel < -8.0f);
+            const bool dead = DIFF && !first && (__builtin_amdgcn_ballot_w64(rel < -160.0f) == ~0ull);
+            if (!dead) {
+            const bool need = (rel > 8.0f) || (first && rel < -8.0f);
             if (__builtin_amdgcn_ballot_w64(need) != 0ull) {
                 const float delta = need ? rel : 0.f;
-                const float alpha = (kt == 0) ? 1.0f : __builtin_amdgcn_exp2f(-delta);
-                mrun[qt] += delta;
+                const float alpha = first ? 1.0f : __builtin_amdgcn_exp2f(-delta);
+                mrun[qt] += delta; mref += delta;
                 lsum[qt] *= alpha;
 #pragma unroll
                 for (int d = 0; d < 2; ++d)
@@ -495,11 +564,11 @@
                     for (int i = 0; i < 16; ++i) O[qt][d][i] *= alpha;
             }
             float ps = 0.f;
-            if (__builtin_amdgcn_ballot_w64(mrun[qt] != 0.f) != 0ull) {
+            if (__builtin_amdgcn_ballot_w64(mref != 0.f) != 0ull) {
 #pragma unroll
                 for (int kh = 0; kh < 2; ++kh)
 #pragma unroll
-                    for (int i = 0; i < 16; ++i) { const float pv = __builtin_amdgcn_exp2f(S[kh][i] - mrun[qt]); S[kh][i] = pv; ps += pv; }
+                    for (int i = 0; i < 16; ++i) { const float pv = __builtin_amdgcn_exp2f(S[kh][i] - mref); S[kh][i] = pv; ps += pv; }
             } else {
 #pragma unroll
                 for (int kh = 0; kh < 2; ++kh)
@@ -522,7 +591,7 @@
                 for (int s2 = 0; s2 < 2; ++s2)
 #pragma unroll
                     for (int d = 0; d < 2; ++d) {
-                        if (DIFF) {
+                        if (MODE != 0) {
                             const unsigned char* va = cur + (d ? vfo1 : vfo0) + (kh * 32 + 16 * s2) * 128;
                             const s16x4 lo = __builtin_amdgcn_ds_read_tr16_b64_v4i16((__attribute__((address_space(3))) s16x4*)(va));
                             const s16x4 hi = __builtin_amdgcn_ds_read_tr16_b64_v4i16((__attribute__((address_space(3))) s16x4*)(va + 8 * 128));
@@ -530,21 +599,23 @@
                         }
                         O[qt][d] = __builtin_amdgcn_mfma_f32_32x32x16_bf16(vfr[kh][s2][d], pf[kh][s2], O[qt][d], 0, 0, 0);
                     }
+            }
             if (DIFF) __builtin_amdgcn_sched_barrier(0);
         }
 }
 
-template <int DQK, bool DIFF>
+template <int DQK, int MODE>
 DI void attn_unit(const bf16_t* __restrict__ Qg, const bf16_t* __restrict__ Kg, const bf16_t* __restrict__ Vg, int q0, bf16_t* __restrict__ outp,
                   float slope2, float lam, float outmul, const float* __restrict__ subln, unsigned char* smem, int wv) {
-    constexpr int NQT = DIFF ? 2 : 1, KS = DIFF ? 2 : DQK / 16, KSTR = DQK * 2 + 16, CPR = DQK / 8, KCH = (64 * CPR + NTHR - 1) / NTHR, KBYTES = 64 * 208;
+    constexpr bool DIFF = (MODE == 1);
+    constexpr int NQT = MODE ? 2 : 1, QW = (MODE == 2) ? 64 : 32, KS = DIFF ? 2 : DQK / 16, KSTR = DQK * 2 + 16, CPR = DQK / 8, KCH = (64 * CPR + NTHR - 1) / NTHR, KBYTES = 64 * 208;
     const int tid = tid_opaque(wv), lane = tid & 63, wid = tid >> 6, r = lane & 31, h = lane >> 5;
-    const int qrow = q0 + wid * 32 + r;
+    const int qrow = q0 + wid * QW + r;
     bf16x8 qf[NQT][KS];
 #pragma unroll
     for (int qt = 0; qt < NQT; ++qt)
 #pragma unroll
-        for (int ks = 0; ks < KS; ++ks) qf[qt][ks] = *(const bf16x8*)(Qg + (size_t)qrow * DQK + qt * 32 + ks * 16 + h * 8);
+        for (int ks = 0; ks < KS; ++ks) qf[qt][ks] = *(const bf16x8*)(Qg + (size_t)(qrow + (MODE == 2 ? 32 * qt : 0)) * DQK + (DIFF ? qt * 32 : 0) + ks * 16 + h * 8);
     f32x16 O[NQT][2];
     float mrun[NQT], lsum[NQT];
 #pragma unroll
@@ -560,10 +631,12 @@
 #pragma unroll
     for (int i = 0; i < KCH; ++i) { const int id = tid + NTHR * i, key = id / CPR, c = id % CPR; koff[i] = key * KSTR + c * 16; kval[i] = id < 64 * CPR; }
     { const int key = tid >> 3, c = tid & 7; voff = KBYTES + key * 128 + ((c ^ (((key >> 1) & 1) << 2)) * 16); }
+    const int c0 = DIFF ? (q0 >> 6) : 0;
+#define ORD(I) (DIFF ? (((I) < SEQ / 64 - c0) ? c0 + (I) : SEQ / 64 - 1 - (I)) : (I))
     u32x4 rk[KCH], rv;
 #pragma unroll
-    for (int i = 0; i < KCH; ++i) if (kval[i]) rk[i] = *(const u32x4*)(Kg + (size_t)(tid + NTHR * i) * 8);
-    rv = *(const u32x4*)(Vg + (size_t)tid * 8);
+    for (int i = 0; i < KCH; ++i) if (kval[i]) rk[i] = *(const u32x4*)(Kg + (size_t)c0 * 64 * DQK + (size_t)(tid + NTHR * i) * 8);
+    rv = *(const u32x4*)(Vg + (size_t)c0 * 64 * 64 + (size_t)tid * 8);
 #pragma unroll
     for (int i = 0; i < KCH; ++i) if (kval[i]) *(u32x4*)(smem + koff[i]) = rk[i];
     *(u32x4*)(smem + voff) = rv;
@@ -575,26 +648,42 @@
     const float qpos = (float)qrow;
 
     u32x4 rk2[KCH], rv2;
-#define AT_LOAD(RK, RV, T) { const int tn_ = (T) < SEQ / 64 ? (T) : SEQ / 64 - 1; _Pragma("unroll") for (int i = 0; i < KCH; ++i) RK[i] = *(const u32x4*)(Kg + (size_t)tn_ * 64 * DQK + (size_t)(kval[i] ? tid + NTHR * i : tid) * 8);     RV = *(const u32x4*)(Vg + (size_t)tn_ * 64 * 64 + (size_t)tid * 8); }
+#define AT_LOAD(RK, RV, T) { const int ti_ = (T) < SEQ / 64 ? (T) : SEQ / 64 - 1; const int tn_ = ORD(ti_); _Pragma("unroll") for (int i = 0; i < KCH; ++i) RK[i] = *(const u32x4*)(Kg + (size_t)tn_ * 64 * DQK + (size_t)(kval[i] ? tid + NTHR * i : tid) * 8);     RV = *(const u32x4*)(Vg + (size_t)tn_ * 64 * 64 + (size_t)tid * 8); }
 #define AT_WRITE(RK, RV, SO) { _Pragma("unroll") for (int i = 0; i < KCH; ++i) if (kval[i]) *(u32x4*)(smem + (SO) + koff[i]) = RK[i]; *(u32x4*)(smem + (SO) + voff) = RV; }
     AT_LOAD(rk2, rv2, 1);
     for (int kt = 0; kt < SEQ / 64; kt += 2) {
         AT_LOAD(rk, rv, kt + 2);
-        attn_tile<DQK, DIFF>(smem, kt, O, mrun, lsum, qf, kfo, vfo0, vfo1, qpos, slope2, h);
+        attn_tile<DQK, MODE>(smem, ORD(kt), kt == 0, O, mrun, lsum, qf, kfo, vfo0, vfo1, qpos, slope2, h);
         AT_WRITE(rk2, rv2, ATT_STAGE);
         __syncthreads();
         AT_LOAD(rk2, rv2, kt + 3);
-        attn_tile<DQK, DIFF>(smem + ATT_STAGE, kt + 1, O, mrun, lsum, qf, kfo, vfo0, vfo1, qpos, slope2, h);
+        attn_tile<DQK, MODE>(smem + ATT_STAGE, ORD(kt + 1), false, O, mrun, lsum, qf, kfo, vfo0, vfo1, qpos, slope2, h);
         AT_WRITE(rk, rv, 0);
         __syncthreads();
     }
 #undef AT_LOAD
 #undef AT_WRITE
+#undef ORD
     const int tid2 = tid_opaque(wv), lane2 = tid2 & 63;
     const int h2 = lane2 >> 5;
     float inv[NQT];
 #pragma unroll
     for (int qt = 0; qt < NQT; ++qt) { const float lt = lsum[qt] + shflx(lsum[qt], 32, lane2); inv[qt] = 1.0f / lt; }
+    if (MODE == 2) {
+#pragma unroll
+        for (int qt = 0; qt < NQT; ++qt) {
+            const int qrow2 = q0 + ((tid2 >> 6) * QW) + 32 * qt + (lane2 & 31);
+            bf16_t* orow = outp + (size_t)qrow2 * XLD;
+#pragma unroll
+            for (int d = 0; d < 2; ++d)
+#pragma unroll
+                for (int g = 0; g < 4; ++g) {
+                    u32x2 w; w.x = pk2(O[qt][d][4 * g] * inv[qt], O[qt][d][4 * g + 1] * inv[qt]); w.y = pk2(O[qt][d][4 * g + 2] * inv[qt], O[qt][d][4 * g + 3] * inv[qt]);
+                    *(u32x2*)(orow + d * 32 + 8 * g + 4 * h2) = w;
+                }
+        }
+        return;
+    }
     float o[2][16];
     if (DIFF) {
         float ss = 0.f;
@@ -634,23 +723,23 @@
     float s1 = 0.f, s2 = 0.f;
     for (int j = 0; j < 32; ++j) { s1 += p.lq1[layer * 32 + j] * p.lk1[layer * 32 + j]; s2 += p.lq2[layer * 32 + j] * p.lk2[layer * 32 + j]; }
     const float lam = __int_as_float(__builtin_amdgcn_readfirstlane(__float_as_int(expf(s1) - expf(s2) + lam_init)));
-    for (int v = bid_opaque(); v < 2048; v += gridDim.x) {
+    for (int v = bid_opaque(); v < 1536; v += gridDim.x) {
         const int base = v & ~255, i = v & 255, j = i >> 3;
         const int u = base + ((i & 7) * 2 + (j >> 4)) * 16 + (j & 15);
         if (u < 512) {
             const int qb = u & 15, hh = (u >> 4) & 3, b = u >> 6;
             const size_t ro = (size_t)(b * 4 + hh) * SEQ * 64;
             const float slope2 = __int_as_float(__builtin_amdgcn_readfirstlane(__float_as_int(exp2f(-2.0f * (float)(hh + 1)) * LOG2E)));
-            attn_unit<64, true>(QC + ro, KC + ro, VC + ro, qb * 256, MIX + (size_t)b * SEQ * XLD + 768 + hh * 64, slope2, lam, outmul,
-                                p.subln + layer * 64, smem, wv);
+            attn_unit<64, 1>(QC + ro, KC + ro, VC + ro, qb * 256, MIX + (size_t)b * SEQ * XLD + 768 + hh * 64, slope2, lam, outmul,
+                             p.subln + layer * 64, smem, wv);
         } else if (u < 1024) {
             const int w = u - 512, qb = w & 15, hh = (w >> 4) & 3, b = w >> 6;
             const size_t rq = (size_t)(b * 4 + hh) * SEQ;
-            attn_unit<96, false>(QB + rq * 96, KB + rq * 96, VB + rq * 64, qb * 256, MIX + (size_t)b * SEQ * XLD + 512 + hh * 64, 0.f, 0.f, 0.f, nullptr, smem, wv);
+            attn_unit<96, 0>(QB + rq * 96, KB + rq * 96, VB + rq * 64, qb * 256, MIX + (size_t)b * SEQ * XLD + 512 + hh * 64, 0.f, 0.f, 0.f, nullptr, smem, wv);
         } else {
-            const int w = u - 1024, qb = w & 15, hh = (w >> 4) & 7, b = w >> 7;
+            const int w = u - 1024, qb = w & 7, hh = (w >> 3) & 7, b = w >> 6;
             const size_t rq = (size_t)(b * 8 + hh) * SEQ, rk = (size_t)(b * 2 + (hh >> 2)) * SEQ;
-            attn_unit<64, false>(QA + rq * 64, KA + rk * 64, VA + rk * 64, qb * 256, MIX + (size_t)b * SEQ * XLD + hh * 64, 0.f, 0.f, 0.f, nullptr, smem, wv);
+            attn_unit<64, 2>(QA + rq * 64, KA + rk * 64, VA + rk * 64, qb * 512, MIX + (size_t)b * SEQ * XLD + hh * 64, 0.f, 0.f, 0.f, nullptr, smem, wv);
         }
     }
 }
@@ -739,7 +828,7 @@
         if (l == 0) gemm_phase((const bf16_t*)(ws + OFF_MIX), XLD, (const bf16_t*)(ws + OFF_WOUT) + (size_t)l * 1024 * XLD, XLD, 1024, M_TOK, 1024, smem, EpiResid2<true>{p.x, XB, SSX}, wv);
         else gemm_phase((const bf16_t*)(ws + OFF_MIX), XLD, (const bf16_t*)(ws + OFF_WOUT) + (size_t)l * 1024 * XLD, XLD, 1024, M_TOK, 1024, smem, EpiResid2<false>{nullptr, XB, SSX}, wv);
         grid_bar(bar, myx, nloc, nx, ep, wv);
-        up_conv_phase(XB, (const bf16_t*)(ws + OFF_WUP) + (size_t)l * DFF2 * XLD, SSX, p.conv_w + (size_t)l * 3 * DFF2, p.conv_b + (size_t)l * DFF2, (bf16_t*)(ws + OFF_ACT), smem, wv);
+        up_conv_phase(XB, (const bf16_t*)(ws + OFF_WUP) + (size_t)l * DFF2 * XLD, SSX, p.conv_w + (size_t)l * 3 * DFF2, p.conv_b + (size_t)l * DFF2, (bf16_t*)(ws + OFF_ACT), smem, wv, ws + OFF_BAR + GB_WORDS * 4);
         grid_bar(bar, myx, nloc, nx, ep, wv);
         gemm_phase((const bf16_t*)(ws + OFF_ACT), ALD, (const bf16_t*)(ws + OFF_WDN) + (size_t)l * 1024 * ALD, ALD, DFF, M_TOK, 1024, smem, EpiResid2<false>{nullptr, XB, SSX}, wv);
         grid_bar(bar, myx, nloc, nx, ep, wv);
@@ -764,7 +853,7 @@
     for (int i = 0; i < 21; ++i) pp[i] = (const float*)d_in[i];
     p.out = (float*)d_out;
     p.ws = (unsigned char*)d_ws;
-    hipMemsetAsync((unsigned char*)d_ws + OFF_BAR, 0, GB_WORDS * 4, stream);
+    hipMemsetAsync((unsigned char*)d_ws + OFF_BAR, 0, GB_WORDS * 4 + 256, stream);
     void* args[] = {&p};
     hipError_t e = hipLaunchCooperativeKernel((void*)mega, dim3(grid_blocks), dim3(NTHR), args, SMEM_TOTAL, stream);
     if (e != hipSuccess) fprintf(stderr, "cooperative launch failed: %s (grid %d)\n", hipGetErrorString(e), grid_blocks);
```

New measurement: 4.035 ms. -8.1%, faster.
